# Kernel tuning notes

Measured on AMD Instinct MI355X. Metric: run time of the kernel, lower is better.

The kernel has to match this reference:

```python
"""One inference step of a hybrid diffusion / flow-matching backbone (1 layer).

Layer (shared by context and latent tokens, post-norm DeepNorm, adaLN modulation):
  h   = LN0(x) * (1 + scale1) + shift1            (shift/scale/gate from SiLU(cond) @ w_ada + b_ada)
  one combined input projection h @ w_in -> [ret q | ret k | ret v | ret gate | s5 input]
  head group A: bidirectional multi-scale retention (4 heads, chunkwise recurrent, per-direction decay)
  head group B: bidirectional S5 diagonal SSM (32 groups x 16 channels, 64-dim complex state each) + GLU
  x   = LN1(alpha * x + gate1 * (concat(A, B) @ w_out))
  h   = LN0(x) * (1 + scale2) + shift2
  x   = LN2(alpha * x + gate2 * squared-ReLU MLP(h))
Context tokens use cond = c_ctx and read only context; latent scans start from the final context states.

Inputs:  x_prompt (BATCH, SEQ, D_MODEL), x_sample (DEC_BATCH, DEC_SEQ, D_MODEL),
  state_ret (DEC_BATCH, DEPTH, 2, RET_HEADS, RET_DK, RET_DV),
  state_s5_re / state_s5_im (DEC_BATCH, DEPTH, 2, S5_GROUPS, S5_STATE), c (DEC_BATCH, D_MODEL), c_ctx (D_MODEL,), weights.
Outputs: (y_prompt (BATCH, SEQ, D_MODEL), y_sample (DEC_BATCH, DEC_SEQ, D_MODEL),
  new_state_ret (BATCH, DEPTH, 2, RET_HEADS, RET_DK, RET_DV),
  new_state_s5_re (BATCH, DEPTH, 2, S5_GROUPS, S5_STATE), new_state_s5_im (same)).
Direction axis (size 2): index 0 = forward scan, 1 = backward scan.
"""
import math
import jax, jax.numpy as jnp
from jax import lax
import numpy as np

D_MODEL = 1024
BATCH = 16
SEQ = 256
DEPTH = 1
DEC_BATCH = 4
DEC_SEQ = 2048

GRID_W = 64
MIX_WIDTH = D_MODEL
RET_WIDTH = MIX_WIDTH // 2
RET_HEADS = 4
RET_DK = RET_WIDTH // RET_HEADS
RET_DV = RET_DK
S5_WIDTH = MIX_WIDTH - RET_WIDTH
S5_CH = 16
S5_GROUPS = S5_WIDTH // S5_CH
S5_STATE = 64
D_FF = 4 * D_MODEL
CTX_CHUNK = 64
N_DIR = 2
ALPHA = (2 * DEPTH) ** 0.25
BETA = (8 * DEPTH) ** -0.25
LN_EPS = 1e-5
IN_COLS = 4 * RET_WIDTH + S5_WIDTH


def _norm(x):
    xf = x.astype(jnp.float32)
    mu = jnp.mean(xf, axis=-1, keepdims=True)
    var = jnp.mean(jnp.square(xf - mu), axis=-1, keepdims=True)
    return ((xf - mu) * lax.rsqrt(var + LN_EPS)).astype(x.dtype)


def _ln_affine(x, g, b):
    return (_norm(x).astype(jnp.float32) * g.astype(jnp.float32) + b.astype(jnp.float32)).astype(x.dtype)


def _retention_forward(q, k, v, log_gamma, s0, chunk, n_chunks):
    b, h, _, dk = q.shape
    dv = v.shape[-1]
    qc = q.reshape(b, h, n_chunks, chunk, dk)
    kc = k.reshape(b, h, n_chunks, chunk, dk)
    vc = v.reshape(b, h, n_chunks, chunk, dv)
    pos = jnp.arange(chunk, dtype=jnp.float32)
    lg = log_gamma[:, None]
    rel = pos[:, None] - pos[None, :]
    decay_mat = jnp.where(rel[None] >= 0, jnp.exp(lg[..., None] * jnp.maximum(rel, 0.0)[None]), 0.0)
    scores = jnp.einsum('bhnid,bhnjd->bhnij', qc, kc) * decay_mat[None, :, None]
    o_intra = jnp.einsum('bhnij,bhnje->bhnie', scores, vc)
    k_dec = kc * jnp.exp(lg * (chunk - 1 - pos))[None, :, None, :, None]
    kv = jnp.einsum('bhnjd,bhnje->nbhde', k_dec, vc)
    chunk_decay = jnp.exp(log_gamma * chunk)[None, :, None, None]

    def step(s, kv_n):
        return chunk_decay * s + kv_n, s

    s_final, s_prev = lax.scan(step, s0, kv)
    o_inter = jnp.einsum('bhnid,nbhde->bhnie', qc, s_prev) * jnp.exp(lg * (pos + 1.0))[None, :, None, :, None]
    o = (o_intra + o_inter).reshape(b, h, n_chunks * chunk, dv)
    return o, s_final


def _bidir_retention(q, k, v, log_gamma2, s0_2, chunk, n_chunks):
    flip = lambda t: jnp.flip(t, axis=2)
    o_f, s_f = _retention_forward(q, k, v, log_gamma2[0], s0_2[:, 0], chunk, n_chunks)
    o_b, s_b = _retention_forward(flip(q), flip(k), flip(v), log_gamma2[1], s0_2[:, 1], chunk, n_chunks)
    return o_f + flip(o_b), jnp.stack([s_f, s_b], axis=1)


def _lin_combine(e1, e2):
    a1, x1 = e1
    a2, x2 = e2
    return a1 * a2, a2 * x1 + x2


def _s5_scan(u_c, a_re, a_im, log_dt, b_mat, s0):
    l = u_c.shape[1]
    a = lax.complex(a_re, a_im)
    a_dt = a * jnp.exp(log_dt)[:, None]
    a_bar = jnp.exp(a_dt)
    b_bar = ((a_bar - 1.0) / a)[..., None] * b_mat
    bu = jnp.einsum('gpc,blgc->blgp', b_bar, u_c)
    a_all = jnp.broadcast_to(a_bar, bu.shape)
    _, s = lax.associative_scan(_lin_combine, (a_all, bu), axis=1)
    steps = jnp.arange(1, l + 1, dtype=jnp.float32)[:, None, None]
    s = s + jnp.exp(steps * a_dt[None])[None] * s0[:, None]
    return s, s[:, -1]


def _bidir_s5(u, a_re2, a_im2, log_dt2, b_re, b_im, c_re, c_im, d_skip, s0_re2, s0_im2):
    f32 = lambda t: t.astype(jnp.float32)
    u_c = u.astype(jnp.complex64)
    b_mat = lax.complex(f32(b_re), f32(b_im))
    c_mat = lax.complex(f32(c_re), f32(c_im))
    s0 = lax.complex(f32(s0_re2), f32(s0_im2))
    s_f, fin_f = _s5_scan(u_c, f32(a_re2[0]), f32(a_im2[0]), f32(log_dt2[0]), b_mat, s0[:, 0])
    s_b, fin_b = _s5_scan(jnp.flip(u_c, axis=1), f32(a_re2[1]), f32(a_im2[1]), f32(log_dt2[1]), b_mat, s0[:, 1])
    s = s_f + jnp.flip(s_b, axis=1)
    y = jnp.real(jnp.einsum('gcp,blgp->blgc', c_mat, s)) + f32(d_skip).reshape(S5_GROUPS, S5_CH) * u
    fin = jnp.stack([fin_f, fin_b], axis=1)
    return y, jnp.real(fin), jnp.imag(fin)


def _trunk_layer(x, cond, ret_s0, s5_s0_re, s5_s0_im, chunk, n_chunks,
                 w_ada, b_ada, w_in, ret_decay, s5_a_re, s5_a_im, s5_log_dt,
                 s5_b_re, s5_b_im, s5_c_re, s5_c_im, s5_d, w_glu, b_glu, w_out,
                 ln1_g, ln1_b, w_ff1, b_ff1, w_ff2, b_ff2, ln2_g, ln2_b):
    bsz, l, _ = x.shape
    mod = jax.nn.silu(cond) @ w_ada + b_ada
    sh1, sc1, g1, sh2, sc2, g2 = jnp.split(mod[:, None, :], 6, axis=-1)
    h = _norm(x) * (1.0 + sc1) + sh1
    proj = h @ w_in
    q, k, v, g, u = jnp.split(proj, [RET_WIDTH, 2 * RET_WIDTH, 3 * RET_WIDTH, 4 * RET_WIDTH], axis=-1)
    heads = lambda t: t.reshape(bsz, l, RET_HEADS, RET_DK).transpose(0, 2, 1, 3).astype(jnp.float32)
    o_ret, ret_state = _bidir_retention(heads(q), heads(k) * (RET_DK ** -0.5), heads(v),
                                        jax.nn.log_sigmoid(ret_decay.astype(jnp.float32)),
                                        ret_s0.astype(jnp.float32), chunk, n_chunks)
    o_ret = _norm(o_ret).transpose(0, 2, 1, 3).reshape(bsz, l, RET_WIDTH)
    o_ret = o_ret * jax.nn.silu(g.astype(jnp.float32))
    y, s5_re, s5_im = _bidir_s5(u.reshape(bsz, l, S5_GROUPS, S5_CH).astype(jnp.float32),
                                s5_a_re, s5_a_im, s5_log_dt, s5_b_re, s5_b_im, s5_c_re, s5_c_im,
                                s5_d, s5_s0_re, s5_s0_im)
    y = jax.nn.gelu(y.reshape(bsz, l, S5_WIDTH))
    y = y * jax.nn.sigmoid(y @ w_glu.astype(jnp.float32) + b_glu.astype(jnp.float32))
    mix = jnp.concatenate([o_ret, y], axis=-1).astype(x.dtype) @ w_out
    x = _ln_affine(ALPHA * x + g1 * mix, ln1_g, ln1_b)
    h = _norm(x) * (1.0 + sc2) + sh2
    f = jnp.square(jax.nn.relu(h @ w_ff1 + b_ff1)) @ w_ff2 + b_ff2
    x = _ln_affine(ALPHA * x + g2 * f, ln2_g, ln2_b)
    return x, ret_state, s5_re, s5_im


def setup_inputs(seed: int = 0) -> dict:
    key = jax.random.key(seed)
    ks = jax.random.split(key, 40)
    nrm = lambda i, shape, s: s * jax.random.normal(ks[i], shape, jnp.float32)
    ret_init = jnp.asarray(np.log(2.0 ** (5 + np.arange(RET_HEADS)) - 1.0), jnp.float32)
    a_im_init = jnp.asarray(np.pi * np.arange(S5_STATE), jnp.float32)
    inp = {}
    inp["x_prompt"] = nrm(0, (BATCH, SEQ, D_MODEL), 1.0)
    inp["x_sample"] = nrm(1, (DEC_BATCH, DEC_SEQ, D_MODEL), 1.0)
    inp["state_ret"] = nrm(2, (DEC_BATCH, DEPTH, N_DIR, RET_HEADS, RET_DK, RET_DV), 1.0)
    inp["state_s5_re"] = nrm(3, (DEC_BATCH, DEPTH, N_DIR, S5_GROUPS, S5_STATE), 0.1)
    inp["state_s5_im"] = nrm(4, (DEC_BATCH, DEPTH, N_DIR, S5_GROUPS, S5_STATE), 0.1)
    inp["c"] = nrm(5, (DEC_BATCH, D_MODEL), 1.0)
    inp["c_ctx"] = nrm(6, (D_MODEL,), 1.0)
    inp["w_ada"] = nrm(7, (DEPTH, D_MODEL, 6 * D_MODEL), 0.5 * D_MODEL ** -0.5)
    inp["b_ada"] = nrm(8, (DEPTH, 6 * D_MODEL), 0.02)
    inp["w_in"] = nrm(9, (DEPTH, D_MODEL, IN_COLS), D_MODEL ** -0.5)
    inp["ret_decay"] = ret_init + nrm(10, (DEPTH, N_DIR, RET_HEADS), 0.05)
    inp["s5_a_re"] = -0.5 + nrm(11, (DEPTH, N_DIR, S5_GROUPS, S5_STATE), 0.01)
    inp["s5_a_im"] = a_im_init + nrm(12, (DEPTH, N_DIR, S5_GROUPS, S5_STATE), 0.01)
    inp["s5_log_dt"] = jax.random.uniform(ks[13], (DEPTH, N_DIR, S5_GROUPS), jnp.float32, math.log(1e-3), math.log(1e-1))
    inp["s5_b_re"] = nrm(14, (DEPTH, S5_GROUPS, S5_STATE, S5_CH), (2.0 * S5_CH) ** -0.5)
    inp["s5_b_im"] = nrm(15, (DEPTH, S5_GROUPS, S5_STATE, S5_CH), (2.0 * S5_CH) ** -0.5)
    inp["s5_c_re"] = nrm(16, (DEPTH, S5_GROUPS, S5_CH, S5_STATE), (2.0 * S5_STATE) ** -0.5)
    inp["s5_c_im"] = nrm(17, (DEPTH, S5_GROUPS, S5_CH, S5_STATE), (2.0 * S5_STATE) ** -0.5)
    inp["s5_d"] = nrm(18, (DEPTH, S5_WIDTH), 1.0)
    inp["w_glu"] = nrm(19, (DEPTH, S5_WIDTH, S5_WIDTH), S5_WIDTH ** -0.5)
    inp["b_glu"] = nrm(20, (DEPTH, S5_WIDTH), 0.02)
    inp["w_out"] = nrm(21, (DEPTH, MIX_WIDTH, D_MODEL), BETA * MIX_WIDTH ** -0.5)
    inp["ln1_g"] = 1.0 + nrm(22, (DEPTH, D_MODEL), 0.02)
    inp["ln1_b"] = nrm(23, (DEPTH, D_MODEL), 0.02)
    inp["w_ff1"] = nrm(24, (DEPTH, D_MODEL, D_FF), D_MODEL ** -0.5)
    inp["b_ff1"] = nrm(25, (DEPTH, D_FF), 0.02)
    inp["w_ff2"] = nrm(26, (DEPTH, D_FF, D_MODEL), BETA * D_FF ** -0.5)
    inp["b_ff2"] = nrm(27, (DEPTH, D_MODEL), 0.02)
    inp["ln2_g"] = 1.0 + nrm(28, (DEPTH, D_MODEL), 0.02)
    inp["ln2_b"] = nrm(29, (DEPTH, D_MODEL), 0.02)
    return inp


def reference(x_prompt, x_sample, state_ret, state_s5_re, state_s5_im, c, c_ctx,
              w_ada, b_ada, w_in, ret_decay, s5_a_re, s5_a_im, s5_log_dt,
              s5_b_re, s5_b_im, s5_c_re, s5_c_im, s5_d, w_glu, b_glu, w_out,
              ln1_g, ln1_b, w_ff1, b_ff1, w_ff2, b_ff2, ln2_g, ln2_b):
    n_ctx_chunks = x_prompt.shape[1] // CTX_CHUNK
    rows = x_sample.shape[1] // GRID_W
    bp = x_prompt.shape[0]
    zeros_ret = jnp.zeros((bp, N_DIR, RET_HEADS, RET_DK, RET_DV), jnp.float32)
    zeros_s5 = jnp.zeros((bp, N_DIR, S5_GROUPS, S5_STATE), jnp.float32)
    y_p, y_s = x_prompt, x_sample
    rets, s5rs, s5is = [], [], []
    for layer in range(DEPTH):
        params = (w_ada[layer], b_ada[layer], w_in[layer], ret_decay[layer], s5_a_re[layer], s5_a_im[layer],
                  s5_log_dt[layer], s5_b_re[layer], s5_b_im[layer], s5_c_re[layer], s5_c_im[layer], s5_d[layer],
                  w_glu[layer], b_glu[layer], w_out[layer], ln1_g[layer], ln1_b[layer], w_ff1[layer], b_ff1[layer],
                  w_ff2[layer], b_ff2[layer], ln2_g[layer], ln2_b[layer])
        y_p, r_st, s5_re, s5_im = _trunk_layer(y_p, c_ctx[None, :], zeros_ret, zeros_s5, zeros_s5,
                                               CTX_CHUNK, n_ctx_chunks, *params)
        rets.append(r_st)
        s5rs.append(s5_re)
        s5is.append(s5_im)
        y_s, _, _, _ = _trunk_layer(y_s, c, state_ret[:, layer], state_s5_re[:, layer], state_s5_im[:, layer],
                                    GRID_W, rows, *params)
    new_state_ret = jnp.stack(rets, axis=1)
    new_state_s5_re = jnp.stack(s5rs, axis=1)
    new_state_s5_im = jnp.stack(s5is, axis=1)
    return (y_p, y_s, new_state_ret, new_state_s5_re, new_state_s5_im)
```

## Files before the change

### kernel.hip

```cpp
#include <hip/hip_runtime.h>
#include <cstdio>
#include <cstdint>
namespace pg8 {
#define PG8_LAS __attribute__((address_space(3)))
typedef unsigned short bf16_t;
typedef short bf16x8 __attribute__((ext_vector_type(8)));
typedef float f32x4 __attribute__((ext_vector_type(4)));
typedef unsigned u32x4 __attribute__((ext_vector_type(4)));
constexpr int BM = 256, BK = 64, HALF = 128, HTB = HALF * BK * 2  , STAGE_BYTES = 8 * HTB, NXCD = 8, WGM = 8;

__host__ __device__ __forceinline__ int lds_byte(int r, int c) { const int st = (r >> 4) * 2 + (c >> 5), rr = r & 15, cc = c & 31, ob = rr * 64 + cc * 2; return st * 1024 + (ob ^ (((ob >> 9) & 1) << 5)); }
__host__ __device__ __forceinline__ void stage_rc(int b, int& R, int& C) { const int st = b / 1024, sb = b % 1024, swz = sb ^ (((sb >> 9) & 1) << 5); R = (st >> 1) * 16 + swz / 64; C = (st & 1) * 32 + (swz % 64) / 2; }
__host__ __device__ __forceinline__ int perm32(int rho) { const int n = rho >> 4, i = rho & 15; return 8 * (i >> 2) + 4 * n + (i & 3); }

struct Unit { int pm, pn; };
struct Gemm { const bf16_t* A; const bf16_t* Bt; int M, N, K; };

struct StaticOrder {
    int nM, nN, nwg, G, c;
    __host__ __device__ void init(int M, int N, int G_, int c_) { nM = M / BM; nN = N / BM; nwg = nM * nN; G = G_; c = c_; }
    __host__ __device__ bool next(int i, Unit& u) const {
        const long L = (long)i * G + c; if (L >= nwg) return false;
        int wgid = (int)L; { const int q = nwg / NXCD, r = nwg % NXCD, xcd = wgid % NXCD, off = wgid / NXCD; wgid = (xcd < r ? xcd * (q + 1) : r * (q + 1) + (xcd - r) * q) + off; }
        const int nig = WGM * nN, gid = wgid / nig, fm = gid * WGM, gsz = (nM - fm) < WGM ? (nM - fm) : WGM;
        u.pm = fm + ((wgid % nig) % gsz); u.pn = (wgid % nig) / gsz; return true;
    }
    __device__ __forceinline__ void a_ready(const Unit&) const {}
    __device__ __forceinline__ void done(const Unit&) const {}
};

__device__ __forceinline__ unsigned cvt_pk_bf16(float lo, float hi) { unsigned r; asm volatile("v_cvt_pk_bf16_f32 %0, %1, %2" : "=v"(r) : "v"(lo), "v"(hi)); return r; }
typedef float f32x2 __attribute__((ext_vector_type(2)));
__device__ __forceinline__ f32x2 gelu_pk(f32x2 v) {
    const f32x2 av = __builtin_elementwise_abs(v), d = av * 0.2316418882f + 1.0f;
    f32x2 t; t.x = __builtin_amdgcn_rcpf(d.x); t.y = __builtin_amdgcn_rcpf(d.y);
    f32x2 q = t * 0.5307027145f + (-0.7265760135f); q = q * t + 0.7107068705f; q = q * t + (-0.142248368f); q = q * t + 0.127414796f; q = q * t;
    const f32x2 s = (v * v) * (-0.72134752044f);
    f32x2 e; e.x = __builtin_amdgcn_exp2f(s.x); e.y = __builtin_amdgcn_exp2f(s.y);
    const f32x2 m = v * (q * e), r = v - m;
    f32x2 o; o.x = v.x < 0.f ? m.x : r.x; o.y = v.y < 0.f ? m.y : r.y; return o;
}

template <int ACT  > struct EpiBf16 {
    static constexpr bool PERM = true, AFTER_DRAIN = false; static_assert(ACT == 0 || ACT == 1, "EpiBf16: ACT is 0 (none) or 1 (gelu_pk)");
    bf16_t* O; int ldc; const float* bias; int split_cols; size_t split_stride; float scale0;
    __device__ __forceinline__ void operator()(const f32x4 (&acc)[2][2][4][2], const Unit& u, int wr, int wc, int fr, int fq) const {
        const int row0 = u.pm * BM + wr * 64 + fr; int colt = u.pn * BM; bf16_t* base = O;
        float sc = 1.f; if (split_cols) { const int t = colt / split_cols; base += (size_t)t * split_stride; colt -= t * split_cols; if (t == 0) sc = scale0; }
        const int col0 = colt + wc * 32 + 8 * fq, bcol0 = u.pn * BM + wc * 32 + 8 * fq;
        f32x4 bv[2][2];
#pragma unroll
        for (int bj = 0; bj < 2; ++bj)
#pragma unroll
            for (int n = 0; n < 2; ++n) bv[bj][n] = bias ? *(const f32x4*)(bias + bcol0 + bj * HALF + 4 * n) : (f32x4){0.f, 0.f, 0.f, 0.f};
#pragma unroll
        for (int ai = 0; ai < 2; ++ai)
#pragma unroll
            for (int m = 0; m < 4; ++m) { bf16_t* rowp = base + (size_t)(row0 + ai * HALF + m * 16) * ldc + col0;
#pragma unroll
                for (int bj = 0; bj < 2; ++bj) { f32x4 v0 = acc[ai][bj][m][0] + bv[bj][0], v1 = acc[ai][bj][m][1] + bv[bj][1];
                    if (ACT == 1) { f32x2 a = gelu_pk((f32x2){v0[0], v0[1]}), b = gelu_pk((f32x2){v0[2], v0[3]}), c = gelu_pk((f32x2){v1[0], v1[1]}), d = gelu_pk((f32x2){v1[2], v1[3]});
                        v0 = (f32x4){a.x, a.y, b.x, b.y}; v1 = (f32x4){c.x, c.y, d.x, d.y}; }
                    v0 = v0 * sc; v1 = v1 * sc; u32x4 w; w.x = cvt_pk_bf16(v0[0], v0[1]); w.y = cvt_pk_bf16(v0[2], v0[3]); w.z = cvt_pk_bf16(v1[0], v1[1]); w.w = cvt_pk_bf16(v1[2], v1[3]);
                    *(u32x4*)(rowp + bj * HALF) = w; } }
    }
};
struct EpiSqRelu {
    static constexpr bool PERM = true, AFTER_DRAIN = false;
    bf16_t* O; int ldc; const float* bias;
    __device__ __forceinline__ void operator()(const f32x4 (&acc)[2][2][4][2], const Unit& u, int wr, int wc, int fr, int fq) const {
        const int row0 = u.pm * BM + wr * 64 + fr; const int col0 = u.pn * BM + wc * 32 + 8 * fq;
        f32x4 bv[2][2];
#pragma unroll
        for (int bj = 0; bj < 2; ++bj)
#pragma unroll
            for (int n = 0; n < 2; ++n) bv[bj][n] = *(const f32x4*)(bias + col0 + bj * HALF + 4 * n);
#pragma unroll
        for (int ai = 0; ai < 2; ++ai)
#pragma unroll
            for (int m = 0; m < 4; ++m) { bf16_t* rowp = O + (size_t)(row0 + ai * HALF + m * 16) * ldc + col0;
#pragma unroll
                for (int bj = 0; bj < 2; ++bj) { f32x4 v0 = acc[ai][bj][m][0] + bv[bj][0], v1 = acc[ai][bj][m][1] + bv[bj][1];
#pragma unroll
                    for (int e = 0; e < 4; ++e) { const float a = fmaxf(v0[e], 0.f), b = fmaxf(v1[e], 0.f); v0[e] = a * a; v1[e] = b * b; }
                    u32x4 w; w.x = cvt_pk_bf16(v0[0], v0[1]); w.y = cvt_pk_bf16(v0[2], v0[3]); w.z = cvt_pk_bf16(v1[0], v1[1]); w.w = cvt_pk_bf16(v1[2], v1[3]);
                    *(u32x4*)(rowp + bj * HALF) = w; } }
    }
};
struct EpiGlu {
    static constexpr bool PERM = true, AFTER_DRAIN = false;
    const bf16_t* Y; int ldy; bf16_t* O; int ldo; int ocol0; const float* bias;
    __device__ __forceinline__ void operator()(const f32x4 (&acc)[2][2][4][2], const Unit& u, int wr, int wc, int fr, int fq) const {
        const int row0 = u.pm * BM + wr * 64 + fr; const int col0 = u.pn * BM + wc * 32 + 8 * fq;
        f32x4 bv[2][2];
#pragma unroll
        for (int bj = 0; bj < 2; ++bj)
#pragma unroll
            for (int n = 0; n < 2; ++n) bv[bj][n] = *(const f32x4*)(bias + col0 + bj * HALF + 4 * n);
#pragma unroll
        for (int ai = 0; ai < 2; ++ai)
#pragma unroll
            for (int m = 0; m < 4; ++m) { const size_t row = (size_t)(row0 + ai * HALF + m * 16);
#pragma unroll
                for (int bj = 0; bj < 2; ++bj) { const f32x4 v0 = acc[ai][bj][m][0] + bv[bj][0], v1 = acc[ai][bj][m][1] + bv[bj][1];
                    const u32x4 yv = *(const u32x4*)(Y + row * ldy + col0 + bj * HALF);
                    float y[8]; y[0] = __uint_as_float(yv.x << 16); y[1] = __uint_as_float(yv.x & 0xffff0000u); y[2] = __uint_as_float(yv.y << 16); y[3] = __uint_as_float(yv.y & 0xffff0000u);
                    y[4] = __uint_as_float(yv.z << 16); y[5] = __uint_as_float(yv.z & 0xffff0000u); y[6] = __uint_as_float(yv.w << 16); y[7] = __uint_as_float(yv.w & 0xffff0000u);
                    float o[8];
#pragma unroll
                    for (int e = 0; e < 4; ++e) { o[e] = y[e] / (1.f + __expf(-v0[e])); o[4 + e] = y[4 + e] / (1.f + __expf(-v1[e])); }
                    u32x4 w; w.x = cvt_pk_bf16(o[0], o[1]); w.y = cvt_pk_bf16(o[2], o[3]); w.z = cvt_pk_bf16(o[4], o[5]); w.w = cvt_pk_bf16(o[6], o[7]);
                    *(u32x4*)(O + row * ldo + ocol0 + col0 + bj * HALF) = w; } }
    }
};
struct EpiRes {
    static constexpr bool PERM = false, AFTER_DRAIN = false;
    const float* xlo; const float* xhi; float* Z; const float* bias; const float* mod; int goff; float alpha;
    __device__ __forceinline__ void operator()(const f32x4 (&acc)[2][2][4][2], const Unit& u, int wr, int wc, int fr, int fq) const {
        const int row0 = u.pm * BM + wr * 64 + fr, col0 = u.pn * BM + wc * 32 + 4 * fq;
        const int ci = u.pm < 16 ? 0 : 1 + ((u.pm - 16) >> 3);
        const float* gp = mod + ci * 6144 + goff;
        f32x4 bv[2][2], gv[2][2];
#pragma unroll
        for (int bj = 0; bj < 2; ++bj)
#pragma unroll
            for (int n = 0; n < 2; ++n) { bv[bj][n] = bias ? *(const f32x4*)(bias + col0 + bj * HALF + n * 16) : (f32x4){0.f, 0.f, 0.f, 0.f}; gv[bj][n] = *(const f32x4*)(gp + col0 + bj * HALF + n * 16); }
#pragma unroll
        for (int ai = 0; ai < 2; ++ai)
#pragma unroll
            for (int m = 0; m < 4; ++m) { const int row = row0 + ai * HALF + m * 16;
                const float* xr = (row < 4096 ? xlo + (size_t)row * 1024 : xhi + (size_t)(row - 4096) * 1024) + col0; float* zr = Z + (size_t)row * 1024 + col0;
#pragma unroll
                for (int bj = 0; bj < 2; ++bj)
#pragma unroll
                    for (int n = 0; n < 2; ++n) { const f32x4 xv = *(const f32x4*)(xr + bj * HALF + n * 16);
                        *(f32x4*)(zr + bj * HALF + n * 16) = xv * alpha + gv[bj][n] * (acc[ai][bj][m][n] + bv[bj][n]); } }
    }
};
template <class Epi, class Sched, bool ALIGN_EPI = false, bool SP2 = false>
__device__ __forceinline__ void gemm_phase(PG8_LAS unsigned char* lds, const Gemm g, const Sched& S, const Epi& E) {
    const int tid = threadIdx.x, wid = __builtin_amdgcn_readfirstlane(tid >> 6), lane = tid & 63, wr = wid >> 2, wc = wid & 3, fr = lane & 15, fq = lane >> 4;
    const int K = g.K, nt = K / BK;
    unsigned voffA[2], voffB[2];
#pragma unroll
    for (int i = 0; i < 2; ++i) { int R, C; stage_rc(tid * 16 + i * 8192, R, C); const int Rb = Epi::PERM ? ((R & ~31) + perm32(R & 31)) : R;
        voffA[i] = (unsigned)(R * K + C) * 2u; voffB[i] = (unsigned)(Rb * K + C) * 2u; }
    const size_t kstep = (size_t)(BK * 2);
    const size_t hstep = (size_t)HALF * K * 2;
    const size_t tstep = 2 * hstep;
    const unsigned ldsw = (unsigned)wid * 1024u;
    const int aoff = lds_byte(wr * 64 + fr, fq * 8), boff = lds_byte(wc * 32 + fr, fq * 8);
#define PG8_SA(b, h) (((b) * 2 + (h)) * HTB)
#define PG8_SB(b, h) ((4 + (b) * 2 + (h)) * HTB)
#define PG8_STAGE(bufoff, gbase, voff) do { _Pragma("unroll") for (int _i = 0; _i < 2; ++_i) \
        __builtin_amdgcn_global_load_lds((const unsigned*)((const char*)(gbase) + (voff)[_i]), (PG8_LAS unsigned*)(lds + (bufoff) + ldsw + _i * 8192), 16, 0, 0); } while (0)
#define PG8_LDA(dst, b, h) do { _Pragma("unroll") for (int m = 0; m < 4; ++m) _Pragma("unroll") for (int k = 0; k < 2; ++k) dst[m][k] = *(const PG8_LAS bf16x8*)(lds + PG8_SA(b, h) + aoff + m * 2048 + k * 1024); } while (0)
#define PG8_LDB(dst, b, h) do { _Pragma("unroll") for (int n = 0; n < 2; ++n) _Pragma("unroll") for (int k = 0; k < 2; ++k) dst[n][k] = *(const PG8_LAS bf16x8*)(lds + PG8_SB(b, h) + boff + n * 2048 + k * 1024); } while (0)
#define PG8_MMA(ai, bj, At, Bt) do { __builtin_amdgcn_s_setprio(1); _Pragma("unroll") for (int m = 0; m < 4; ++m) _Pragma("unroll") for (int n = 0; n < 2; ++n) _Pragma("unroll") for (int k = 0; k < 2; ++k) \
        acc[ai][bj][m][n] = __builtin_amdgcn_mfma_f32_16x16x32_bf16(Bt[n][k], At[m][k], acc[ai][bj][m][n], 0, 0, 0); __builtin_amdgcn_s_setprio(0); } while (0)
#define PG8_WAIT_V(n) asm volatile("s_waitcnt vmcnt(" #n ")" ::: "memory")
#define PG8_WAIT_L(n) asm volatile("s_waitcnt lgkmcnt(" #n ")" ::: "memory")
#define PG8_BAR __builtin_amdgcn_s_barrier()
#define PG8_SCHED __builtin_amdgcn_sched_barrier(0)
    Unit cur, nxt; int ui = 0;
    if (!S.next(0, cur)) return;
    f32x4 acc[2][2][4][2];
#pragma unroll
    for (int a = 0; a < 2; ++a)
#pragma unroll
        for (int b = 0; b < 2; ++b)
#pragma unroll
            for (int m = 0; m < 4; ++m)
#pragma unroll
                for (int n = 0; n < 2; ++n) acc[a][b][m][n] = (f32x4){0.f, 0.f, 0.f, 0.f};
    bf16x8 At[4][2], B0[2][2], B1[2][2];
    const char* cA = (const char*)g.A + (size_t)cur.pm * tstep; const char* cB = (const char*)g.Bt + (size_t)cur.pn * tstep;
    S.a_ready(cur);
    if constexpr (SP2) {
        PG8_STAGE(PG8_SB(0, 0), cB, voffB); PG8_STAGE(PG8_SB(0, 1), cB + hstep, voffB); PG8_STAGE(PG8_SA(0, 0), cA, voffA); PG8_STAGE(PG8_SA(0, 1), cA + hstep, voffA);
        if (wr == 1) PG8_BAR;
        PG8_WAIT_V(2); PG8_BAR;
        PG8_STAGE(PG8_SB(1, 0), cB + kstep, voffB); PG8_STAGE(PG8_SA(1, 0), cA + kstep, voffA); PG8_STAGE(PG8_SB(1, 1), cB + hstep + kstep, voffB);
        PG8_WAIT_V(6); PG8_BAR;
    } else {
        PG8_STAGE(PG8_SB(0, 0), cB, voffB); PG8_STAGE(PG8_SA(0, 0), cA, voffA); PG8_STAGE(PG8_SB(0, 1), cB + hstep, voffB); PG8_STAGE(PG8_SA(0, 1), cA + hstep, voffA);
        if (wr == 1) PG8_BAR;
        PG8_WAIT_V(4); PG8_BAR;
        PG8_STAGE(PG8_SB(1, 0), cB + kstep, voffB); PG8_STAGE(PG8_SA(1, 0), cA + kstep, voffA); PG8_STAGE(PG8_SB(1, 1), cB + hstep + kstep, voffB);
        PG8_WAIT_V(6); PG8_BAR;
    }
    for (;;) {
        const bool has_next = S.next(ui + 1, nxt);
        const char* nA = has_next ? (const char*)g.A + (size_t)nxt.pm * tstep : cA; const char* nB = has_next ? (const char*)g.Bt + (size_t)nxt.pn * tstep : cB;
        for (int t = 0; t < nt; t += 2) {
            const bool last = (t == nt - 2);
            const char* a1 = cA + (size_t)(t + 1) * kstep;
            const char* a2 = last ? nA : cA + (size_t)(t + 2) * kstep; const char* b2 = last ? nB : cB + (size_t)(t + 2) * kstep;
            const char* a3 = a2 + kstep; const char* b3 = b2 + kstep;
            if (last && has_next) S.a_ready(nxt);
            if constexpr (SP2) {
            PG8_LDB(B0, 0, 0); PG8_LDB(B1, 0, 1); PG8_SCHED; PG8_LDA(At, 0, 0); PG8_STAGE(PG8_SA(1, 1), a1 + hstep, voffA);
            PG8_WAIT_V(8); PG8_WAIT_L(0); PG8_BAR; PG8_MMA(0, 0, At, B0); PG8_MMA(0, 1, At, B1); PG8_BAR; PG8_SCHED;
            PG8_LDA(At, 0, 1); PG8_STAGE(PG8_SB(0, 0), b2, voffB); PG8_STAGE(PG8_SB(0, 1), b2 + hstep, voffB); PG8_STAGE(PG8_SA(0, 0), a2, voffA);
            PG8_WAIT_V(8); PG8_WAIT_L(0); PG8_BAR; PG8_MMA(1, 0, At, B0); PG8_MMA(1, 1, At, B1); PG8_BAR; PG8_SCHED;
            PG8_LDB(B0, 1, 0); PG8_LDB(B1, 1, 1); PG8_SCHED; PG8_LDA(At, 1, 0); PG8_STAGE(PG8_SA(0, 1), a2 + hstep, voffA);
            PG8_WAIT_V(8); PG8_WAIT_L(0); PG8_BAR; PG8_MMA(0, 0, At, B0); PG8_MMA(0, 1, At, B1); PG8_BAR; PG8_SCHED;
            PG8_LDA(At, 1, 1); PG8_STAGE(PG8_SB(1, 0), b3, voffB); PG8_STAGE(PG8_SB(1, 1), b3 + hstep, voffB); PG8_STAGE(PG8_SA(1, 0), a3, voffA);
            PG8_WAIT_V(8); PG8_WAIT_L(0); PG8_BAR; PG8_MMA(1, 0, At, B0); PG8_MMA(1, 1, At, B1); PG8_BAR; PG8_SCHED;
            } else {
            PG8_LDB(B0, 0, 0); PG8_SCHED; PG8_LDA(At, 0, 0); PG8_STAGE(PG8_SA(1, 1), a1 + hstep, voffA);
            PG8_WAIT_L(8); PG8_BAR; PG8_WAIT_L(0); PG8_MMA(0, 0, At, B0); PG8_BAR; PG8_SCHED;
            PG8_LDB(B1, 0, 1); PG8_STAGE(PG8_SB(0, 0), b2, voffB);
            PG8_BAR; PG8_WAIT_L(0); PG8_MMA(0, 1, At, B1); PG8_BAR;
            PG8_LDA(At, 0, 1); PG8_STAGE(PG8_SA(0, 0), a2, voffA);
            PG8_BAR; PG8_WAIT_L(0); PG8_MMA(1, 0, At, B0); PG8_BAR; PG8_SCHED;
            PG8_STAGE(PG8_SB(0, 1), b2 + hstep, voffB);
            PG8_WAIT_V(6); PG8_BAR; PG8_MMA(1, 1, At, B1); PG8_BAR;
            PG8_LDB(B0, 1, 0); PG8_SCHED; PG8_LDA(At, 1, 0); PG8_STAGE(PG8_SA(0, 1), a2 + hstep, voffA);
            PG8_WAIT_L(8); PG8_BAR; PG8_WAIT_L(0); PG8_MMA(0, 0, At, B0); PG8_BAR; PG8_SCHED;
            PG8_LDB(B1, 1, 1); PG8_STAGE(PG8_SB(1, 0), b3, voffB);
            PG8_BAR; PG8_WAIT_L(0); PG8_MMA(0, 1, At, B1); PG8_BAR;
            PG8_LDA(At, 1, 1); PG8_STAGE(PG8_SA(1, 0), a3, voffA);
            PG8_BAR; PG8_WAIT_L(0); PG8_MMA(1, 0, At, B0); PG8_BAR; PG8_SCHED;
            PG8_STAGE(PG8_SB(1, 1), b3 + hstep, voffB);
            PG8_WAIT_V(6); PG8_BAR; PG8_MMA(1, 1, At, B1); PG8_BAR;
            }
        }
        if constexpr (ALIGN_EPI) { if (wr == 0) PG8_BAR; }
        if constexpr (!Epi::AFTER_DRAIN) { E(acc, cur, wr, wc, fr, fq); S.done(cur); }
        if (!has_next) break;
#pragma unroll
        for (int a = 0; a < 2; ++a)
#pragma unroll
            for (int b = 0; b < 2; ++b)
#pragma unroll
                for (int m = 0; m < 4; ++m)
#pragma unroll
                    for (int n = 0; n < 2; ++n) acc[a][b][m][n] = (f32x4){0.f, 0.f, 0.f, 0.f};
        cur = nxt; cA = nA; cB = nB; ++ui;
        if constexpr (ALIGN_EPI) { if (wr == 1) PG8_BAR; }
    }
    PG8_WAIT_V(0);
    if constexpr (!ALIGN_EPI) { if (wr == 0) PG8_BAR; }
    PG8_BAR;
    if constexpr (Epi::AFTER_DRAIN) { E.fused(acc, cur, wr, wc, fr, fq, lds, wid, lane); S.done(cur); }
#undef PG8_SA
#undef PG8_SB
#undef PG8_STAGE
#undef PG8_LDA
#undef PG8_LDB
#undef PG8_MMA
#undef PG8_WAIT_V
#undef PG8_WAIT_L
#undef PG8_BAR
#undef PG8_SCHED
}
}
#ifndef PG8_SP2
#define PG8_SP2 true
#endif
#ifndef PG8_ALIGN
#define PG8_ALIGN true
#endif
constexpr int NWAVES = 8;
constexpr int D = 1024, NTOK = 12288, NCTX = 4096, INC = 2560, FF = 4096, SW = 512;
constexpr int N_RET_UNITS = 192;
constexpr int N_S5_TASKS = 192 * 32;
constexpr float LN_EPS = 1e-5f;
constexpr float ALPHA = 1.18920711500272f;
constexpr float KSCALE = 0.08838834764831845f;
constexpr float LOG2E = 1.4426950408889634f;

constexpr size_t MiB = 1u << 20;
constexpr size_t WS_CTL = 0, CTL_ZERO_BYTES = 64 * 1024;
constexpr size_t WS_MOD = 1 * MiB;
constexpr size_t WS_ABAR = 2 * MiB, WS_AT = WS_ABAR + 64 * 1024, WS_BTAB = WS_ABAR + 128 * 1024, WS_CTAB = WS_ABAR + 512 * 1024;
constexpr size_t WS_WIN = 4 * MiB, WS_WGLU = 9 * MiB, WS_WOUT = 10 * MiB, WS_WFF1 = 12 * MiB, WS_WFF2 = 20 * MiB;
constexpr size_t WS_H = 28 * MiB;
constexpr size_t WS_X1 = 52 * MiB;
constexpr size_t WS_PROJ = 100 * MiB;
constexpr size_t WS_KV = 160 * MiB;
constexpr size_t WS_E = 176 * MiB;
constexpr size_t WS_MIX = 184 * MiB;
constexpr size_t WS_YG = 208 * MiB;
constexpr size_t WS_FFH = 100 * MiB;
constexpr size_t WS_END = 220 * MiB;
constexpr int CW_BAR = 4096;

constexpr int RING_BYTES = 131072, LDSCTL_OFF = RING_BYTES, MISC_OFF = LDSCTL_OFF + 320, LDS_BYTES = 147456;

#define GAS __attribute__((address_space(1)))
#define LAS __attribute__((address_space(3)))
typedef unsigned short bf16;
typedef unsigned v4u __attribute__((ext_vector_type(4)));
typedef float f32x4 __attribute__((ext_vector_type(4)));
typedef float f32x2 __attribute__((ext_vector_type(2)));
typedef short bf16x8 __attribute__((ext_vector_type(8)));
#define LDS_WAIT() asm volatile("s_waitcnt lgkmcnt(0)" ::: "memory")
__device__ __forceinline__ unsigned f2bf(float f) { unsigned u = __builtin_bit_cast(unsigned, f); return (u + 0x7fffu + ((u >> 16) & 1u)) >> 16; }
__device__ __forceinline__ unsigned pk2(float lo, float hi) { return f2bf(lo) | (f2bf(hi) << 16); }
__device__ __forceinline__ float bf2f(unsigned short b) { return __uint_as_float((unsigned)b << 16); }
__device__ __forceinline__ float bflo(unsigned w) { return __uint_as_float(w << 16); }
__device__ __forceinline__ float bfhi(unsigned w) { return __uint_as_float(w & 0xffff0000u); }

#define XB_TMO      128
#define XB_XCNT(j)  (256  + 64 * (j))
#define XB_XSUB(j)  (1280 + 64 * (j))
#define XB_XGEN(j)  (2304 + 64 * (j))
#define XB_TOP      3328
#define XB_TOPGEN   3392
#define XCD_BAR_WORDS 3456
#define XB_SPIN_CAP (1u << 18)
__device__ __forceinline__ unsigned xb_ld(unsigned* p)              { return __hip_atomic_load(p, __ATOMIC_RELAXED, __HIP_MEMORY_SCOPE_AGENT); }
__device__ __forceinline__ unsigned xb_add(unsigned* p, unsigned v) { return __hip_atomic_fetch_add(p, v, __ATOMIC_RELAXED, __HIP_MEMORY_SCOPE_AGENT); }
__device__ __forceinline__ unsigned xb_xcc_id() { return (unsigned)__builtin_amdgcn_s_getreg((3 << 11) | 20) & 0xFu; }
#define XB_SPIN(cond, bar) do { unsigned _sp = 0; while (cond) { __builtin_amdgcn_s_sleep(1); \
    if ((++_sp & 255u) == 0u) { if (xb_ld(&(bar)[XB_TMO])) break; if (_sp > XB_SPIN_CAP) { atomicAdd(&(bar)[XB_TMO], 1u); break; } } } } while (0)
struct XcdBarrier { unsigned* bar; unsigned x; volatile LAS unsigned* st; };
__device__ __forceinline__ XcdBarrier xcd_barrier_post(unsigned* bar, volatile LAS unsigned* st) {
    XcdBarrier b; b.bar = bar; b.x = xb_xcc_id(); b.st = st;
    if (threadIdx.x == 0) (void)xb_add(&bar[XB_XCNT(b.x)], 1u);
    return b;
}
__device__ __forceinline__ void xcd_barrier_complete(unsigned* bar, unsigned x, unsigned& nloc, unsigned& nx) {
    const unsigned G = gridDim.x * gridDim.y * gridDim.z;
    unsigned sum, cnt, mine, sp = 0u;
    for (;;) {
        sum = 0u; cnt = 0u; mine = 0u;
#pragma unroll
        for (unsigned j = 0; j < 16; ++j) { const unsigned c = xb_ld(&bar[XB_XCNT(j)]); sum += c; cnt += (c > 0u) ? 1u : 0u; mine = (j == x) ? c : mine; }
        if (sum == G) break;
        __builtin_amdgcn_s_sleep(1);
        if ((++sp & 255u) == 0u) { if (xb_ld(&bar[XB_TMO])) break; if (sp > XB_SPIN_CAP) { atomicAdd(&bar[XB_TMO], 1u); break; } }
    }
    nloc = mine > 0u ? mine : 1u; nx = cnt > 0u ? cnt : 1u;
}
__device__ __forceinline__ void xcd_barrier(const XcdBarrier& b) {
    asm volatile("s_waitcnt vmcnt(0)" ::: "memory");
    __syncthreads();
    if (threadIdx.x == 0) {
        unsigned* bar = b.bar;
        __builtin_amdgcn_s_waitcnt(0);
        unsigned nloc = b.st[0], nx = b.st[1];
        if (nloc == 0u) { xcd_barrier_complete(bar, b.x, nloc, nx); b.st[0] = nloc; b.st[1] = nx; }
        const unsigned old = xb_add(&bar[XB_XSUB(b.x)], 1u);
        const unsigned gen = old / nloc;
        if (old + 1u == (gen + 1u) * nloc) {
            __builtin_amdgcn_fence(__ATOMIC_RELEASE, "agent");
            asm volatile("s_waitcnt vmcnt(0)" ::: "memory");
            const unsigned og = xb_add(&bar[XB_TOP], 1u);
            const unsigned tg = og / nx;
            if (og + 1u == (tg + 1u) * nx) xb_add(&bar[XB_TOPGEN], 1u);
            else XB_SPIN(xb_ld(&bar[XB_TOPGEN]) == tg, bar);
            __builtin_amdgcn_fence(__ATOMIC_ACQUIRE, "agent");
            xb_add(&bar[XB_XGEN(b.x)], 1u);
            asm volatile("s_waitcnt vmcnt(0)" ::: "memory");
        } else {
            XB_SPIN(xb_ld(&bar[XB_XGEN(b.x)]) == gen, bar);
            __builtin_amdgcn_fence(__ATOMIC_ACQUIRE, "agent");
            asm volatile("s_waitcnt vmcnt(0)" ::: "memory");
        }
    }
    __syncthreads();
}

__device__ __forceinline__ float wave_sum(float v) {
#pragma unroll
    for (int o = 1; o < 64; o <<= 1) v += __shfl_xor(v, o);
    return v;
}
__device__ __forceinline__ float sum16(float v) {
    v += __shfl_xor(v, 1); v += __shfl_xor(v, 2); v += __shfl_xor(v, 4); v += __shfl_xor(v, 8); return v;
}
__device__ __forceinline__ float siluf(float v) { return v / (1.f + __expf(-v)); }
__device__ __forceinline__ float gelu_tanh(float x) {
    const float z = 0.7978845608028654f * (x + 0.044715f * x * x * x);
    const float t = 1.f - 2.f / (__expf(2.f * z) + 1.f);
    return 0.5f * x * (1.f + t);
}
__device__ __forceinline__ float log2_sigmoid(float x) { return -log1pf(expf(-x)) * LOG2E; }
__device__ __forceinline__ bf16x8 zero8() { return (bf16x8){0, 0, 0, 0, 0, 0, 0, 0}; }

__device__ __forceinline__ void p0_transpose_item(const float* W, int K, int N, bf16* WT, LAS float* scr, int item, int lane, int s0, int s1, float s) {
    const int nblk = N / 32, kb = item / nblk, nb = item % nblk, k0 = 64 * kb, n0 = 32 * nb;
    const float mul = (n0 >= s0 && n0 < s1) ? s : 1.f;
#pragma unroll 8
    for (int i = 0; i < 32; ++i) { const int kk = 2 * i + (lane >> 5); scr[kk * 33 + (lane & 31)] = W[(size_t)(k0 + kk) * N + n0 + (lane & 31)] * mul; }
    LDS_WAIT(); asm volatile("" ::: "memory");
    const int c = lane & 7;
#pragma unroll
    for (int j = 0; j < 4; ++j) { const int n = (lane >> 3) + 8 * j; const LAS float* sp = scr + (8 * c) * 33 + n;
        v4u o; o.x = pk2(sp[0 * 33], sp[1 * 33]); o.y = pk2(sp[2 * 33], sp[3 * 33]); o.z = pk2(sp[4 * 33], sp[5 * 33]); o.w = pk2(sp[6 * 33], sp[7 * 33]);
        *(GAS v4u*)(WT + (size_t)(n0 + n) * K + k0 + 8 * c) = o; }
    LDS_WAIT(); asm volatile("" ::: "memory");
}
__device__ __forceinline__ void p0_mod_item(LAS unsigned char* lds, int item, int tid, const float* c_ctx, const float* c, const float* w_ada, const float* b_ada, float* mod) {
    LAS float* sc = (LAS float*)lds; LAS float* red = (LAS float*)(lds + 20480);
    for (int i = tid; i < 5 * 1024; i += 512) { const int ci = i >> 10, k = i & 1023; const float v = (ci == 0) ? c_ctx[k] : c[(ci - 1) * 1024 + k]; sc[i] = siluf(v); }
    __syncthreads();
    const int col = tid & 31, kg = tid >> 5, n0 = item * 32;
    float acc[5] = {0.f, 0.f, 0.f, 0.f, 0.f};
#pragma unroll 16
    for (int kk = 0; kk < 64; ++kk) { const int k = kg * 64 + kk; const float w = w_ada[(size_t)k * 6144 + n0 + col];
#pragma unroll
        for (int ci = 0; ci < 5; ++ci) acc[ci] += sc[ci * 1024 + k] * w; }
#pragma unroll
    for (int ci = 0; ci < 5; ++ci) red[(kg * 5 + ci) * 32 + col] = acc[ci];
    __syncthreads();
    if (tid < 160) { const int ci = tid >> 5, c2 = tid & 31; float s = b_ada[n0 + c2];
#pragma unroll
        for (int g = 0; g < 16; ++g) s += red[(g * 5 + ci) * 32 + c2];
        mod[ci * 6144 + n0 + c2] = s; }
    __syncthreads();
}
__device__ __forceinline__ void p0_tab_item(int idx, const float* a_re, const float* a_im, const float* log_dt, const float* b_re, const float* b_im, f32x2* abar, f32x2* at, bf16* btab) {
    const int dir = idx >> 11, g = (idx >> 6) & 31, p = idx & 63;
    const double are = (double)a_re[idx], aim = (double)a_im[idx], dt = exp((double)log_dt[dir * 32 + g]);
    const double x = are * dt, y = aim * dt;
    const double ex = exp(x), br = ex * cos(y), bi = ex * sin(y);
    const double e64 = exp(64.0 * x);
    abar[idx] = (f32x2){(float)br, (float)bi};
    at[idx] = (f32x2){(float)(e64 * cos(64.0 * y)), (float)(e64 * sin(64.0 * y))};
    const double nr = br - 1.0, ni = bi, den = are * are + aim * aim;
    const float cr = (float)((nr * are + ni * aim) / den), cim = (float)((ni * are - nr * aim) / den);
    const float* pre = b_re + (g * 64 + p) * 16; const float* pim = b_im + (g * 64 + p) * 16;
    bf16* rre = btab + (size_t)((g * 2 + dir) * 128 + p) * 16; bf16* rim = btab + (size_t)((g * 2 + dir) * 128 + 64 + p) * 16;
#pragma unroll
    for (int c = 0; c < 16; ++c) { const float r = pre[c], i = pim[c]; rre[c] = (bf16)f2bf(cr * r - cim * i); rim[c] = (bf16)f2bf(cr * i + cim * r); }
}

__device__ __forceinline__ void row_load(const float* xrow, int lane, f32x4 (&v)[4]) {
    const GAS f32x4* xr = (const GAS f32x4*)xrow + lane;
#pragma unroll
    for (int j = 0; j < 4; ++j) v[j] = xr[64 * j];
}
__device__ __forceinline__ void row_norm(f32x4 (&v)[4]) {
    float s = 0.f;
#pragma unroll
    for (int j = 0; j < 4; ++j) s += (v[j].x + v[j].y) + (v[j].z + v[j].w);
    const float mean = wave_sum(s) * (1.f / D); float s2 = 0.f;
#pragma unroll
    for (int j = 0; j < 4; ++j) { v[j] = v[j] - mean; s2 += (v[j].x * v[j].x + v[j].y * v[j].y) + (v[j].z * v[j].z + v[j].w * v[j].w); }
    const float rstd = 1.f / sqrtf(wave_sum(s2) * (1.f / D) + LN_EPS);
#pragma unroll
    for (int j = 0; j < 4; ++j) v[j] = v[j] * rstd;
}
__device__ __forceinline__ void row_mod_store(const f32x4 (&v)[4], const float* sh, const float* scl, bf16* orow, int lane) {
    GAS unsigned long long* o8 = (GAS unsigned long long*)orow + lane;
#pragma unroll
    for (int j = 0; j < 4; ++j) { const f32x4 a = *((const GAS f32x4*)sh + lane + 64 * j), b = *((const GAS f32x4*)scl + lane + 64 * j);
        const f32x4 r = v[j] * (b + 1.f) + a;
        o8[64 * j] = (unsigned long long)pk2(r.x, r.y) | ((unsigned long long)pk2(r.z, r.w) << 32); }
}
__device__ __forceinline__ int cond_of_row(int m) { return m < NCTX ? 0 : 1 + ((m - NCTX) >> 11); }

struct RetUnit { int b, h, sc, row0, lu; bool ctx; };
__device__ __forceinline__ RetUnit ret_unit(int u) {
    RetUnit r; r.ctx = u < 64;
    if (r.ctx) { r.b = u >> 2; r.h = u & 3; r.sc = 0; r.row0 = r.b * 256; r.lu = 0; }
    else { const int lu = u - 64; r.lu = lu; r.b = lu >> 5; r.h = (lu >> 3) & 3; r.sc = lu & 7; r.row0 = NCTX + r.b * 2048 + r.sc * 256; }
    return r;
}
#define MFMA16(a, b, c) __builtin_amdgcn_mfma_f32_16x16x32_bf16((a), (b), (c), 0, 0, 0)

__device__ __forceinline__ void ret_states_unit(LAS unsigned char* lds, int u, int tid, const bf16* proj, const float* ret_decay, float* kvws, float* out_state) {
    const int lane = tid & 63, w = __builtin_amdgcn_readfirstlane(tid >> 6), fr = lane & 15, fq = lane >> 4;
    const RetUnit U = ret_unit(u);
    const float lgf = log2_sigmoid(ret_decay[U.h]), lgb = log2_sigmoid(ret_decay[4 + U.h]);
    LAS bf16* Vt = (LAS bf16*)lds; LAS bf16* Kft = (LAS bf16*)(lds + 18432); LAS bf16* Kbt = (LAS bf16*)(lds + 36864);
    f32x4 acc[2][8];
#pragma unroll
    for (int a = 0; a < 2; ++a)
#pragma unroll
        for (int c = 0; c < 8; ++c) acc[a][c] = (f32x4){0.f, 0.f, 0.f, 0.f};
    const int dir = w >> 2, dvb = (w & 3) * 32;
    for (int sl = 0; sl < 4; ++sl) {
        __syncthreads();
#pragma unroll
        for (int i = 0; i < 2; ++i) { const int idx = tid + 512 * i, tt = idx & 63, ch = idx >> 6, tl = 64 * sl + tt;
            const bf16* rp = proj + (size_t)(U.row0 + tl) * INC + U.h * 128 + ch * 8;
            const v4u kv = *(const GAS v4u*)(rp + 512), vv = *(const GAS v4u*)(rp + 1024);
            const float wf = exp2f((float)(255 - tl) * lgf), wb = exp2f((float)tl * lgb);
            const unsigned kw[4] = {kv.x, kv.y, kv.z, kv.w}, vw[4] = {vv.x, vv.y, vv.z, vv.w};
#pragma unroll
            for (int e = 0; e < 4; ++e) { const int r0 = (ch * 8 + 2 * e) * 72 + tt, r1 = r0 + 72;
                Vt[r0] = (bf16)(vw[e] & 0xffffu); Vt[r1] = (bf16)(vw[e] >> 16);
                const float k0 = bflo(kw[e]), k1 = bfhi(kw[e]);
                Kft[r0] = (bf16)f2bf(k0 * wf); Kft[r1] = (bf16)f2bf(k1 * wf); Kbt[r0] = (bf16)f2bf(k0 * wb); Kbt[r1] = (bf16)f2bf(k1 * wb); } }
        __syncthreads();
        const LAS bf16* Kt = dir ? Kbt : Kft;
        bf16x8 af[2][2];
#pragma unroll
        for (int rb = 0; rb < 2; ++rb)
#pragma unroll
            for (int ks = 0; ks < 2; ++ks) af[rb][ks] = *(const LAS bf16x8*)(Vt + (dvb + 16 * rb + fr) * 72 + 32 * ks + 8 * fq);
#pragma unroll
        for (int cb = 0; cb < 8; ++cb)
#pragma unroll
            for (int ks = 0; ks < 2; ++ks) { const bf16x8 bfr = *(const LAS bf16x8*)(Kt + (16 * cb + fr) * 72 + 32 * ks + 8 * fq);
#pragma unroll
                for (int rb = 0; rb < 2; ++rb) acc[rb][cb] = MFMA16(af[rb][ks], bfr, acc[rb][cb]); }
    }
    if (U.ctx) { float* o = out_state + (size_t)((U.b * 2 + dir) * 4 + U.h) * 16384;
#pragma unroll
        for (int rb = 0; rb < 2; ++rb)
#pragma unroll
            for (int cb = 0; cb < 8; ++cb) *(GAS f32x4*)(o + (16 * cb + fr) * 128 + dvb + 16 * rb + 4 * fq) = acc[rb][cb]; }
    else { float* o = kvws + ((size_t)U.lu * 2 + dir) * 16384;
#pragma unroll
        for (int rb = 0; rb < 2; ++rb)
#pragma unroll
            for (int cb = 0; cb < 8; ++cb)
#pragma unroll
                for (int r = 0; r < 4; ++r) o[(dvb + 16 * rb + 4 * fq + r) * 128 + 16 * cb + fr] = acc[rb][cb][r]; }
}

__device__ __forceinline__ bf16x8 scale8(bf16x8 q, float s) {
    bf16x8 r;
#pragma unroll
    for (int e = 0; e < 8; ++e) r[e] = (short)f2bf(bf2f((unsigned short)q[e]) * s);
    return r;
}
__device__ __forceinline__ void ret_out_unit(LAS unsigned char* lds, int u, int tid, const bf16* proj, const float* ret_decay, const float* kvws, const float* state_ret, bf16* mix) {
    const int lane = tid & 63, w = __builtin_amdgcn_readfirstlane(tid >> 6), fr = lane & 15, fq = lane >> 4;
    const RetUnit U = ret_unit(u);
    const float lgf = log2_sigmoid(ret_decay[U.h]), lgb = log2_sigmoid(ret_decay[4 + U.h]);
    LAS bf16* Ks = (LAS bf16*)lds;
    LAS bf16* Vt = (LAS bf16*)(lds + 17408);
    LAS bf16* Ps = (LAS bf16*)(lds + 35840 + w * 4608);
    bf16x8 qf[2][4];
#pragma unroll
    for (int rb = 0; rb < 2; ++rb)
#pragma unroll
        for (int ks = 0; ks < 4; ++ks) qf[rb][ks] = *(const GAS bf16x8*)(proj + (size_t)(U.row0 + 32 * w + 16 * rb + fr) * INC + U.h * 128 + 32 * ks + 8 * fq);
    f32x4 o[2][8];
#pragma unroll
    for (int a = 0; a < 2; ++a)
#pragma unroll
        for (int c = 0; c < 8; ++c) o[a][c] = (f32x4){0.f, 0.f, 0.f, 0.f};
    for (int j = 0; j < 4; ++j) {
        __syncthreads();
#pragma unroll
        for (int i = 0; i < 2; ++i) { const int idx = tid + 512 * i;
            { const int r = idx >> 4, ch = idx & 15;
              *(LAS v4u*)(Ks + r * 136 + ch * 8) = *(const GAS v4u*)(proj + (size_t)(U.row0 + 64 * j + r) * INC + 512 + U.h * 128 + ch * 8); }
            { const int tt = idx & 63, ch = idx >> 6;
              const v4u vv = *(const GAS v4u*)(proj + (size_t)(U.row0 + 64 * j + tt) * INC + 1024 + U.h * 128 + ch * 8);
              const unsigned vw[4] = {vv.x, vv.y, vv.z, vv.w};
#pragma unroll
              for (int e = 0; e < 4; ++e) { Vt[(ch * 8 + 2 * e) * 72 + tt] = (bf16)(vw[e] & 0xffffu); Vt[(ch * 8 + 2 * e + 1) * 72 + tt] = (bf16)(vw[e] >> 16); } } }
        __syncthreads();
#pragma unroll
        for (int cb = 0; cb < 4; ++cb) {
            bf16x8 kf[4];
#pragma unroll
            for (int ks = 0; ks < 4; ++ks) kf[ks] = *(const LAS bf16x8*)(Ks + (16 * cb + fr) * 136 + 32 * ks + 8 * fq);
#pragma unroll
            for (int rb = 0; rb < 2; ++rb) { f32x4 s = (f32x4){0.f, 0.f, 0.f, 0.f};
#pragma unroll
                for (int ks = 0; ks < 4; ++ks) s = MFMA16(qf[rb][ks], kf[ks], s);
#pragma unroll
                for (int r = 0; r < 4; ++r) { const int d = (32 * w + 16 * rb + 4 * fq + r) - (64 * j + 16 * cb + fr);
                    const float dec = d > 0 ? exp2f((float)d * lgf) : (d < 0 ? exp2f((float)(-d) * lgb) : 2.f);
                    Ps[(16 * rb + 4 * fq + r) * 72 + 16 * cb + fr] = (bf16)f2bf(s[r] * dec); } } }
        LDS_WAIT();
        bf16x8 pf[2][2];
#pragma unroll
        for (int rb = 0; rb < 2; ++rb)
#pragma unroll
            for (int ks = 0; ks < 2; ++ks) pf[rb][ks] = *(const LAS bf16x8*)(Ps + (16 * rb + fr) * 72 + 32 * ks + 8 * fq);
#pragma unroll
        for (int cb = 0; cb < 8; ++cb)
#pragma unroll
            for (int ks = 0; ks < 2; ++ks) { const bf16x8 vf = *(const LAS bf16x8*)(Vt + (16 * cb + fr) * 72 + 32 * ks + 8 * fq);
#pragma unroll
                for (int rb = 0; rb < 2; ++rb) o[rb][cb] = MFMA16(pf[rb][ks], vf, o[rb][cb]); }
    }
    if (!U.ctx) {
        for (int dir = 0; dir < 2; ++dir) {
            const float lg = dir ? lgb : lgf;
            float rs[2];
#pragma unroll
            for (int rb = 0; rb < 2; ++rb) { const int i = 32 * w + 16 * rb + fr; rs[rb] = exp2f((float)(dir ? (256 - i) : (i + 1)) * lg); }
            for (int s2 = 0; s2 < 2; ++s2) {
                __syncthreads();
                { const int dv = tid >> 2, q4 = tid & 3, dk0 = 64 * s2 + 16 * q4;
                  float a[16];
#pragma unroll
                  for (int e = 0; e < 16; ++e) a[e] = 0.f;
                  const int lub = U.lu & ~7;
                  const int lo = dir ? U.sc + 1 : 0, hi = dir ? 8 : U.sc;
                  for (int s = lo; s < hi; ++s) { const float wgt = exp2f(256.f * (float)(dir ? (s - U.sc - 1) : (U.sc - 1 - s)) * lg);
                      const float* p = kvws + ((size_t)(lub + s) * 2 + dir) * 16384 + dv * 128 + dk0;
#pragma unroll
                      for (int e4 = 0; e4 < 4; ++e4) { const f32x4 t = *(const GAS f32x4*)(p + 4 * e4); a[4 * e4] += wgt * t.x; a[4 * e4 + 1] += wgt * t.y; a[4 * e4 + 2] += wgt * t.z; a[4 * e4 + 3] += wgt * t.w; } }
                  { const float wgt0 = exp2f(256.f * (float)(dir ? (7 - U.sc) : U.sc) * lg);
                    const float* s0p = state_ret + (size_t)((U.b * 2 + dir) * 4 + U.h) * 16384 + dv;
#pragma unroll
                    for (int e = 0; e < 16; ++e) a[e] += wgt0 * s0p[(dk0 + e) * 128]; }
                  v4u w0, w1; w0.x = pk2(a[0], a[1]); w0.y = pk2(a[2], a[3]); w0.z = pk2(a[4], a[5]); w0.w = pk2(a[6], a[7]);
                  w1.x = pk2(a[8], a[9]); w1.y = pk2(a[10], a[11]); w1.z = pk2(a[12], a[13]); w1.w = pk2(a[14], a[15]);
                  *(LAS v4u*)(Vt + dv * 72 + 16 * q4) = w0; *(LAS v4u*)(Vt + dv * 72 + 16 * q4 + 8) = w1; }
                __syncthreads();
                bf16x8 qs[2][2];
#pragma unroll
                for (int rb = 0; rb < 2; ++rb) { qs[rb][0] = scale8(s2 ? qf[rb][2] : qf[rb][0], rs[rb]); qs[rb][1] = scale8(s2 ? qf[rb][3] : qf[rb][1], rs[rb]); }
#pragma unroll
                for (int cb = 0; cb < 8; ++cb)
#pragma unroll
                    for (int ks = 0; ks < 2; ++ks) { const bf16x8 vf = *(const LAS bf16x8*)(Vt + (16 * cb + fr) * 72 + 32 * ks + 8 * fq);
#pragma unroll
                        for (int rb = 0; rb < 2; ++rb) o[rb][cb] = MFMA16(qs[rb][ks], vf, o[rb][cb]); }
            }
        }
    }
#pragma unroll
    for (int rb = 0; rb < 2; ++rb)
#pragma unroll
        for (int r = 0; r < 4; ++r) {
            float s = 0.f;
#pragma unroll
            for (int cb = 0; cb < 8; ++cb) s += o[rb][cb][r];
            const float mean = sum16(s) * (1.f / 128.f); float q = 0.f;
#pragma unroll
            for (int cb = 0; cb < 8; ++cb) { const float d = o[rb][cb][r] - mean; q += d * d; }
            const float rstd = 1.f / sqrtf(sum16(q) * (1.f / 128.f) + LN_EPS);
            const size_t tok = (size_t)(U.row0 + 32 * w + 16 * rb + 4 * fq + r);
            const bf16* gp = proj + tok * INC + 1536 + U.h * 128 + fr; bf16* mp = mix + tok * D + U.h * 128 + fr;
#pragma unroll
            for (int cb = 0; cb < 8; ++cb) { const float g = bf2f(gp[16 * cb]); mp[16 * cb] = (bf16)f2bf((o[rb][cb][r] - mean) * rstd * siluf(g)); }
        }
}

struct S5Ptrs { const bf16* proj; const f32x2* abar; const f32x2* at; const bf16* btab; const bf16* ctab; f32x2* E; const float* s0_re; const float* s0_im; const float* dskip; bf16* yg; float* out_re; float* out_im; };
__device__ __forceinline__ void s5_task(const bool fin, LAS unsigned char* wl, int task, int lane, const S5Ptrs& P) {
    constexpr bool FINAL = true;
    const int crow = task >> 5, g = task & 31, fr = lane & 15, fq = lane >> 4;
    const bool ctx = crow < 64;
    const int b = ctx ? (crow >> 2) : ((crow - 64) >> 5), n = ctx ? (crow & 3) : ((crow - 64) & 31), nc = ctx ? 4 : 32, crow0 = crow - n;
    const int tok0 = crow * 64;
    LAS float* bu = (LAS float*)wl;
    LAS bf16* sb = (LAS bf16*)(wl + 8448);
    f32x4 yacc[4];
#pragma unroll
    for (int i = 0; i < 4; ++i) yacc[i] = (f32x4){0.f, 0.f, 0.f, 0.f};
    bf16x8 cf[4];
    if (FINAL) {
#pragma unroll
        for (int ks = 0; ks < 4; ++ks) cf[ks] = *(const GAS bf16x8*)(P.ctab + (size_t)(g * 16 + fr) * 128 + 32 * ks + 8 * fq);
    }
#pragma unroll
    for (int dir = 0; dir < 2; ++dir) {
        const int ti = (dir * 32 + g) * 64 + lane;
        const f32x2 ab = P.abar[ti];
        float sre = 0.f, sim = 0.f;
        if (FINAL) {
            const f32x2 A = P.at[ti];
            if (fin && !ctx) { const int si = ((b * 2 + dir) * 32 + g) * 64 + lane; sre = P.s0_re[si]; sim = P.s0_im[si]; }
            const f32x2* ep = P.E + ((size_t)(crow0 * 32 + g) * 2 + dir) * 64 + lane;
            f32x2 e[32];
#pragma unroll
            for (int j = 0; j < 32; ++j) e[j] = (j < nc) ? ep[(size_t)j * 4096] : (f32x2){0.f, 0.f};
#pragma unroll
            for (int jj = 0; jj < 32; ++jj) { const int j = dir ? 31 - jj : jj;
                const bool use = fin && (dir ? (j < nc && j > n) : (j < n));
                if (use) { const float nr = A.x * sre - A.y * sim + e[j].x, ni = A.x * sim + A.y * sre + e[j].y; sre = nr; sim = ni; } }
        }
        bf16x8 bfg[8];
#pragma unroll
        for (int cb = 0; cb < 8; ++cb) bfg[cb] = fq < 2 ? *(const GAS bf16x8*)(P.btab + (size_t)((g * 2 + dir) * 128 + cb * 16 + fr) * 16 + 8 * fq) : zero8();
#pragma unroll
        for (int si = 0; si < 4; ++si) {
            const int sub = dir ? 3 - si : si;
            const bf16x8 ua = fq < 2 ? *(const GAS bf16x8*)(P.proj + (size_t)(tok0 + 16 * sub + fr) * INC + 2048 + g * 16 + 8 * fq) : zero8();
#pragma unroll
            for (int cb = 0; cb < 8; ++cb) { const f32x4 a = MFMA16(ua, bfg[cb], ((f32x4){0.f, 0.f, 0.f, 0.f}));
#pragma unroll
                for (int r = 0; r < 4; ++r) bu[(4 * fq + r) * 132 + cb * 16 + fr] = a[r]; }
            LDS_WAIT();
            for (int i = 0; i < 16; ++i) { const int t = dir ? 15 - i : i;
                const float bre = bu[t * 132 + lane], bim = bu[t * 132 + 64 + lane];
                const float nr = ab.x * sre - ab.y * sim + bre, ni = ab.x * sim + ab.y * sre + bim; sre = nr; sim = ni;
                if (FINAL) { sb[t * 136 + lane] = (bf16)f2bf(sre); sb[t * 136 + 64 + lane] = (bf16)f2bf(sim); } }
            if (FINAL) {
                LDS_WAIT();
#pragma unroll
                for (int ks = 0; ks < 4; ++ks) { const bf16x8 sa = *(const LAS bf16x8*)(sb + fr * 136 + 32 * ks + 8 * fq); yacc[sub] = MFMA16(sa, cf[ks], yacc[sub]); }
            }
            LDS_WAIT();
        }
        if (!fin) P.E[((size_t)(crow * 32 + g) * 2 + dir) * 64 + lane] = (f32x2){sre, sim};
        else if (ctx && (dir ? n == 0 : n == nc - 1)) { const int oi = ((b * 2 + dir) * 32 + g) * 64 + lane; P.out_re[oi] = sre; P.out_im[oi] = sim; }
    }
    if (fin) {
        const float dsk = P.dskip[g * 16 + fr];
#pragma unroll
        for (int sub = 0; sub < 4; ++sub)
#pragma unroll
            for (int r = 0; r < 4; ++r) { const size_t tok = (size_t)(tok0 + 16 * sub + 4 * fq + r);
                const float uu = bf2f(P.proj[tok * INC + 2048 + g * 16 + fr]);
                P.yg[tok * SW + g * 16 + fr] = (bf16)f2bf(gelu_tanh(yacc[sub][r] + dsk * uu)); }
    }
}

struct Args { const float* in[30]; float* out; unsigned char* ws; };
__global__ void __launch_bounds__(NWAVES * 64, 2) fwd_kernel(Args args) {
    extern __shared__ __attribute__((aligned(16))) unsigned char lds_raw[];
    LAS unsigned char* lds = (LAS unsigned char*)lds_raw;
    volatile LAS unsigned* MISC = (volatile LAS unsigned*)(lds + MISC_OFF);
    const int tid = threadIdx.x, lane = tid & 63, wave = __builtin_amdgcn_readfirstlane(tid >> 6);
    const int G = gridDim.x, bid = blockIdx.x;
    const int gw = bid * NWAVES + wave, NGW = G * NWAVES;
    unsigned char* ws = args.ws;
    for (int u = tid; u < (LDS_BYTES - LDSCTL_OFF) / 4; u += NWAVES * 64) ((LAS unsigned*)(lds + LDSCTL_OFF))[u] = 0u;
    __syncthreads();
    XcdBarrier bar = xcd_barrier_post((unsigned*)(ws + WS_CTL) + CW_BAR, MISC + 8);

    const float* x_prompt = args.in[0]; const float* x_sample = args.in[1]; const float* state_ret = args.in[2];
    const float* state_s5_re = args.in[3]; const float* state_s5_im = args.in[4]; const float* c_lat = args.in[5]; const float* c_ctx = args.in[6];
    const float* w_ada = args.in[7]; const float* b_ada = args.in[8]; const float* w_in = args.in[9]; const float* ret_decay = args.in[10];
    const float* s5_a_re = args.in[11]; const float* s5_a_im = args.in[12]; const float* s5_log_dt = args.in[13];
    const float* s5_b_re = args.in[14]; const float* s5_b_im = args.in[15]; const float* s5_c_re = args.in[16]; const float* s5_c_im = args.in[17];
    const float* s5_d = args.in[18]; const float* w_glu = args.in[19]; const float* b_glu = args.in[20]; const float* w_out = args.in[21];
    const float* ln1_g = args.in[22]; const float* ln1_b = args.in[23]; const float* w_ff1 = args.in[24]; const float* b_ff1 = args.in[25];
    const float* w_ff2 = args.in[26]; const float* b_ff2 = args.in[27]; const float* ln2_g = args.in[28]; const float* ln2_b = args.in[29];
    float* out = args.out;
    float* out_y = out;
    float* out_state = out + (size_t)NTOK * D;
    float* out_s5re = out_state + (size_t)16 * 2 * 4 * 128 * 128;
    float* out_s5im = out_s5re + 16 * 2 * 32 * 64;

    float* mod = (float*)(ws + WS_MOD);
    f32x2* abar = (f32x2*)(ws + WS_ABAR); f32x2* atab = (f32x2*)(ws + WS_AT); bf16* btab = (bf16*)(ws + WS_BTAB); bf16* ctab = (bf16*)(ws + WS_CTAB);
    bf16* WinT = (bf16*)(ws + WS_WIN); bf16* WgluT = (bf16*)(ws + WS_WGLU); bf16* WoutT = (bf16*)(ws + WS_WOUT); bf16* Wff1T = (bf16*)(ws + WS_WFF1); bf16* Wff2T = (bf16*)(ws + WS_WFF2);
    bf16* H = (bf16*)(ws + WS_H); float* X1 = (float*)(ws + WS_X1); bf16* PROJ = (bf16*)(ws + WS_PROJ); float* KV = (float*)(ws + WS_KV);
    f32x2* E = (f32x2*)(ws + WS_E); bf16* MIX = (bf16*)(ws + WS_MIX); bf16* YG = (bf16*)(ws + WS_YG); bf16* FFH = (bf16*)(ws + WS_FFH);

    {
        for (int it = bid; it < 192; it += G) p0_mod_item(lds, it, tid, c_ctx, c_lat, w_ada, b_ada, mod);
        {
            const int t0 = bid * 512 + tid, TT = G * 512;
            for (int i = t0; i < 4096; i += TT) p0_tab_item(i, s5_a_re, s5_a_im, s5_log_dt, s5_b_re, s5_b_im, abar, atab, btab);
            for (int i = t0; i < 32768; i += TT) { const int gc = i >> 6, p = i & 63; ctab[gc * 128 + p] = (bf16)f2bf(s5_c_re[i]); ctab[gc * 128 + 64 + p] = (bf16)f2bf(-s5_c_im[i]); }
        }
        __syncthreads();
        LAS float* scr = (LAS float*)(lds + wave * 16384);
        constexpr int I_IN = (D / 64) * (INC / 32), I_GLU = (SW / 64) * (SW / 32), I_OUT = (D / 64) * (D / 32), I_F1 = (D / 64) * (FF / 32), I_F2 = (FF / 64) * (D / 32);
        constexpr int NITEMS = I_IN + I_GLU + I_OUT + I_F1 + I_F2;
        for (int it = gw; it < NITEMS; it += NGW) {
            int r = it;
            if (r < I_IN) { p0_transpose_item(w_in, D, INC, WinT, scr, r, lane, 512, 1024, KSCALE); continue; } r -= I_IN;
            if (r < I_GLU) { p0_transpose_item(w_glu, SW, SW, WgluT, scr, r, lane, 0, 0, 1.f); continue; } r -= I_GLU;
            if (r < I_OUT) { p0_transpose_item(w_out, D, D, WoutT, scr, r, lane, 0, 0, 1.f); continue; } r -= I_OUT;
            if (r < I_F1) { p0_transpose_item(w_ff1, D, FF, Wff1T, scr, r, lane, 0, 0, 1.f); continue; } r -= I_F1;
            p0_transpose_item(w_ff2, FF, D, Wff2T, scr, r, lane, 0, 0, 1.f);
        }
    }
    xcd_barrier(bar);

    for (int m = gw; m < NTOK; m += NGW) {
        const float* xr = m < NCTX ? x_prompt + (size_t)m * D : x_sample + (size_t)(m - NCTX) * D;
        const float* mp = mod + cond_of_row(m) * 6144;
        f32x4 v[4]; row_load(xr, lane, v); row_norm(v); row_mod_store(v, mp, mp + 1024, H + (size_t)m * D, lane);
    }
    xcd_barrier(bar);

    {
        pg8::Gemm g{H, WinT, NTOK, INC, D}; pg8::StaticOrder S; S.init(NTOK, INC, G, bid);
        pg8::EpiBf16<0> Ep{PROJ, INC, nullptr, 0, 0, 1.f};
        pg8::gemm_phase<pg8::EpiBf16<0>, pg8::StaticOrder, PG8_ALIGN, PG8_SP2>(lds, g, S, Ep);
    }
    xcd_barrier(bar);

    S5Ptrs SP{PROJ, abar, atab, btab, ctab, E, state_s5_re, state_s5_im, s5_d, YG, out_s5re, out_s5im};
    for (int u = bid; u < N_RET_UNITS; u += G) ret_states_unit(lds, u, tid, PROJ, ret_decay, KV, out_state);
    __syncthreads();
    for (int t = gw; t < N_S5_TASKS; t += NGW) s5_task(false, lds + wave * 12800, t, lane, SP);
    xcd_barrier(bar);

    for (int u = bid; u < N_RET_UNITS; u += G) ret_out_unit(lds, u, tid, PROJ, ret_decay, KV, state_ret, MIX);
    __syncthreads();
    for (int t = gw; t < N_S5_TASKS; t += NGW) s5_task(true, lds + wave * 12800, t, lane, SP);
    xcd_barrier(bar);

    {
        pg8::Gemm g{YG, WgluT, NTOK, SW, SW}; pg8::StaticOrder S; S.init(NTOK, SW, G, bid);
        pg8::EpiGlu Ep{YG, SW, MIX, D, 512, b_glu};
        pg8::gemm_phase<pg8::EpiGlu, pg8::StaticOrder, PG8_ALIGN, PG8_SP2>(lds, g, S, Ep);
    }
    xcd_barrier(bar);

    {
        pg8::Gemm g{MIX, WoutT, NTOK, D, D}; pg8::StaticOrder S; S.init(NTOK, D, G, bid);
        pg8::EpiRes Ep{x_prompt, x_sample, out_y, nullptr, mod, 2048, ALPHA};
        pg8::gemm_phase<pg8::EpiRes, pg8::StaticOrder, PG8_ALIGN, PG8_SP2>(lds, g, S, Ep);
    }
    xcd_barrier(bar);

    for (int m = gw; m < NTOK; m += NGW) {
        const float* mp = mod + cond_of_row(m) * 6144;
        f32x4 v[4]; row_load(out_y + (size_t)m * D, lane, v); row_norm(v);
        GAS f32x4* xo = (GAS f32x4*)(X1 + (size_t)m * D) + lane;
#pragma unroll
        for (int j = 0; j < 4; ++j) { v[j] = v[j] * *((const GAS f32x4*)ln1_g + lane + 64 * j) + *((const GAS f32x4*)ln1_b + lane + 64 * j); xo[64 * j] = v[j]; }
        row_norm(v); row_mod_store(v, mp + 3072, mp + 4096, H + (size_t)m * D, lane);
    }
    xcd_barrier(bar);

    {
        pg8::Gemm g{H, Wff1T, NTOK, FF, D}; pg8::StaticOrder S; S.init(NTOK, FF, G, bid);
        pg8::EpiSqRelu Ep{FFH, FF, b_ff1};
        pg8::gemm_phase<pg8::EpiSqRelu, pg8::StaticOrder, PG8_ALIGN, PG8_SP2>(lds, g, S, Ep);
    }
    xcd_barrier(bar);

    {
        pg8::Gemm g{FFH, Wff2T, NTOK, D, FF}; pg8::StaticOrder S; S.init(NTOK, D, G, bid);
        pg8::EpiRes Ep{X1, X1 + (size_t)NCTX * D, out_y, b_ff2, mod, 5120, ALPHA};
        pg8::gemm_phase<pg8::EpiRes, pg8::StaticOrder, PG8_ALIGN, PG8_SP2>(lds, g, S, Ep);
    }
    xcd_barrier(bar);

    for (int m = gw; m < NTOK; m += NGW) {
        f32x4 v[4]; row_load(out_y + (size_t)m * D, lane, v); row_norm(v);
        GAS f32x4* yo = (GAS f32x4*)(out_y + (size_t)m * D) + lane;
#pragma unroll
        for (int j = 0; j < 4; ++j) yo[64 * j] = v[j] * *((const GAS f32x4*)ln2_g + lane + 64 * j) + *((const GAS f32x4*)ln2_b + lane + 64 * j);
    }
}

extern "C" void kernel_launch(void* const* d_in, const int* in_sizes, int n_in, void* d_out, int out_size, void* d_ws, size_t ws_size, hipStream_t stream) {
    static int grid = 0;
    if (grid == 0) {
        if (n_in != 30 || ws_size < WS_END) { fprintf(stderr, "kernel_launch: built for 30 inputs and >= %zu bytes of workspace; got n_in %d, ws %zu; nothing launched\n", (size_t)WS_END, n_in, ws_size); grid = -1; return; }
        int dev = 0, cus = 0, per_cu = 0;
        if (hipGetDevice(&dev) != hipSuccess || hipDeviceGetAttribute(&cus, hipDeviceAttributeMultiprocessorCount, dev) != hipSuccess) { fprintf(stderr, "kernel_launch: device query failed\n"); grid = -1; return; }
        if (hipFuncSetAttribute((const void*)fwd_kernel, hipFuncAttributeMaxDynamicSharedMemorySize, LDS_BYTES) != hipSuccess) { fprintf(stderr, "kernel_launch: hipFuncSetAttribute failed\n"); grid = -1; return; }
        if (hipOccupancyMaxActiveBlocksPerMultiprocessor(&per_cu, (const void*)fwd_kernel, NWAVES * 64, LDS_BYTES) != hipSuccess || per_cu < 1) {
            fprintf(stderr, "kernel_launch: occupancy query reports %d workgroups per CU; nothing launched\n", per_cu); (void)hipGetLastError(); grid = -1; return; }
        grid = cus;
    }
    if (grid < 0) return;
    (void)hipMemsetAsync((char*)d_ws + WS_CTL, 0, CTL_ZERO_BYTES, stream);
    Args a{};
    for (int i = 0; i < 30; ++i) a.in[i] = (const float*)d_in[i];
    a.out = (float*)d_out; a.ws = (unsigned char*)d_ws;
    hipLaunchKernelGGL(fwd_kernel, dim3(grid), dim3(NWAVES * 64), LDS_BYTES, stream, a);
}
```

Measured before the change: 637.3 us.

## Recast S5 scan as chunked Toeplitz MFMA with precomputed kernels, fuse retention/S5 phases

Replaces the per-wave S5 recurrence tasks with a chunked formulation. A new precompute stage builds per-group Toeplitz intra-chunk kernels (TZY) and state-injection weights (WE) from A, B, C and D powers. A short 16-step-stride carry scan then runs in LDS, and the outputs come from MFMA against these tables, removing one S5 pass and a global barrier. Retention KV is stored as bf16, global loads are prefetched into registers, and the GLU GEMM overlaps ret_out by assigning it to the spare workgroups. It also hardcodes a 256-CU grid split and adds bf16 precision loss in the kernels.

```diff
diff --git a/kernel.hip b/kernel.hip
--- a/kernel.hip
+++ b/kernel.hip
@@ -139,7 +139,8 @@
 };
 template <class Epi, class Sched, bool ALIGN_EPI = false, bool SP2 = false>
 __device__ __forceinline__ void gemm_phase(PG8_LAS unsigned char* lds, const Gemm g, const Sched& S, const Epi& E) {
-    const int tid = threadIdx.x, wid = __builtin_amdgcn_readfirstlane(tid >> 6), lane = tid & 63, wr = wid >> 2, wc = wid & 3, fr = lane & 15, fq = lane >> 4;
+    int tid_ = threadIdx.x; asm volatile("" : "+v"(tid_));
+    const int tid = tid_, wid = __builtin_amdgcn_readfirstlane(tid >> 6), lane = tid & 63, wr = wid >> 2, wc = wid & 3, fr = lane & 15, fq = lane >> 4;
     const int K = g.K, nt = K / BK;
     unsigned voffA[2], voffB[2];
 #pragma unroll
@@ -265,7 +266,7 @@
 constexpr int NWAVES = 8;
 constexpr int D = 1024, NTOK = 12288, NCTX = 4096, INC = 2560, FF = 4096, SW = 512;
 constexpr int N_RET_UNITS = 192;
-constexpr int N_S5_TASKS = 192 * 32;
+constexpr int N_S5_ITEMS = 192;
 constexpr float LN_EPS = 1e-5f;
 constexpr float ALPHA = 1.18920711500272f;
 constexpr float KSCALE = 0.08838834764831845f;
@@ -284,10 +285,13 @@
 constexpr size_t WS_MIX = 184 * MiB;
 constexpr size_t WS_YG = 208 * MiB;
 constexpr size_t WS_FFH = 100 * MiB;
-constexpr size_t WS_END = 220 * MiB;
+constexpr size_t WS_TZY = 220 * MiB;
+constexpr size_t WS_WE = 228 * MiB;
+constexpr size_t WS_END = 232 * MiB;
 constexpr int CW_BAR = 4096;
 
-constexpr int RING_BYTES = 131072, LDSCTL_OFF = RING_BYTES, MISC_OFF = LDSCTL_OFF + 320, LDS_BYTES = 147456;
+constexpr int RING_BYTES = 131072, S5_LDS_BYTES = 2 * 128 * 528, LDSCTL_OFF = S5_LDS_BYTES, MISC_OFF = LDSCTL_OFF + 320, LDS_BYTES = 147456;
+static_assert(S5_LDS_BYTES >= RING_BYTES && MISC_OFF + 128 <= LDS_BYTES, "LDS map");
 
 #define GAS __attribute__((address_space(1)))
 #define LAS __attribute__((address_space(3)))
@@ -297,8 +301,10 @@
 typedef float f32x2 __attribute__((ext_vector_type(2)));
 typedef short bf16x8 __attribute__((ext_vector_type(8)));
 #define LDS_WAIT() asm volatile("s_waitcnt lgkmcnt(0)" ::: "memory")
-__device__ __forceinline__ unsigned f2bf(float f) { unsigned u = __builtin_bit_cast(unsigned, f); return (u + 0x7fffu + ((u >> 16) & 1u)) >> 16; }
-__device__ __forceinline__ unsigned pk2(float lo, float hi) { return f2bf(lo) | (f2bf(hi) << 16); }
+typedef __bf16 bf16x2_t __attribute__((ext_vector_type(2)));
+__device__ __forceinline__ unsigned pk2(float lo, float hi) { unsigned r; asm("v_cvt_pk_bf16_f32 %0, %1, %2" : "=v"(r) : "v"(lo), "v"(hi)); return r; }
+__device__ __forceinline__ unsigned f2bf(float f) { return pk2(f, f) & 0xffffu; }
+__device__ __forceinline__ unsigned pk2c(float lo, float hi) { const f32x2 v = {lo, hi}; const bf16x2_t b = __builtin_convertvector(v, bf16x2_t); return __builtin_bit_cast(unsigned, b); }
 __device__ __forceinline__ float bf2f(unsigned short b) { return __uint_as_float((unsigned)b << 16); }
 __device__ __forceinline__ float bflo(unsigned w) { return __uint_as_float(w << 16); }
 __device__ __forceinline__ float bfhi(unsigned w) { return __uint_as_float(w & 0xffff0000u); }
@@ -413,20 +419,89 @@
         mod[ci * 6144 + n0 + c2] = s; }
     __syncthreads();
 }
-__device__ __forceinline__ void p0_tab_item(int idx, const float* a_re, const float* a_im, const float* log_dt, const float* b_re, const float* b_im, f32x2* abar, f32x2* at, bf16* btab) {
-    const int dir = idx >> 11, g = (idx >> 6) & 31, p = idx & 63;
-    const double are = (double)a_re[idx], aim = (double)a_im[idx], dt = exp((double)log_dt[dir * 32 + g]);
-    const double x = are * dt, y = aim * dt;
-    const double ex = exp(x), br = ex * cos(y), bi = ex * sin(y);
-    const double e64 = exp(64.0 * x);
-    abar[idx] = (f32x2){(float)br, (float)bi};
-    at[idx] = (f32x2){(float)(e64 * cos(64.0 * y)), (float)(e64 * sin(64.0 * y))};
-    const double nr = br - 1.0, ni = bi, den = are * are + aim * aim;
-    const float cr = (float)((nr * are + ni * aim) / den), cim = (float)((ni * are - nr * aim) / den);
-    const float* pre = b_re + (g * 64 + p) * 16; const float* pim = b_im + (g * 64 + p) * 16;
-    bf16* rre = btab + (size_t)((g * 2 + dir) * 128 + p) * 16; bf16* rim = btab + (size_t)((g * 2 + dir) * 128 + 64 + p) * 16;
-#pragma unroll
-    for (int c = 0; c < 16; ++c) { const float r = pre[c], i = pim[c]; rre[c] = (bf16)f2bf(cr * r - cim * i); rim[c] = (bf16)f2bf(cr * i + cim * r); }
+__device__ __forceinline__ void p0_s5tab_item(LAS unsigned char* lds, int g, int dir, int tid, const float* a_re, const float* a_im, const float* log_dt, const float* b_re, const float* b_im,
+                                              const float* c_re, const float* c_im, const float* dskip, f32x2* a16, bf16* tzy, bf16* we) {
+    LAS f32x2* Cc = (LAS f32x2*)lds;
+    LAS f32x2* BB = (LAS f32x2*)(lds + 8192);
+    LAS f32x2* PW = (LAS f32x2*)(lds + 24576);
+    LAS float* KK = (LAS float*)(lds + 33280);
+    LAS float* K0 = (LAS float*)(lds + 54016);
+    LAS float* DS = (LAS float*)(lds + 55296);
+    if (tid < 128) {
+        const int od = tid >> 6, d = od ? 1 - dir : dir, p = tid & 63, idx = (d * 32 + g) * 64 + p;
+        const double are = (double)a_re[idx], aim = (double)a_im[idx], dt = exp((double)log_dt[d * 32 + g]);
+        const double x = are * dt, y = aim * dt, ex = exp(x), br = ex * cos(y), bi = ex * sin(y);
+        if (od == 0) { double pr = 1.0, pi = 0.0;
+            for (int l = 0; l <= 16; ++l) { PW[l * 64 + p] = (f32x2){(float)pr, (float)pi}; const double nr = pr * br - pi * bi, ni = pr * bi + pi * br; pr = nr; pi = ni; }
+            a16[idx] = PW[16 * 64 + p]; }
+        const double nr = br - 1.0, ni = bi, den = are * are + aim * aim;
+        const float cr = (float)((nr * are + ni * aim) / den), cim = (float)((ni * are - nr * aim) / den);
+        const float* pre = b_re + (g * 64 + p) * 16; const float* pim = b_im + (g * 64 + p) * 16;
+#pragma unroll
+        for (int c = 0; c < 16; ++c) { const float r = pre[c], i = pim[c]; BB[(od * 64 + p) * 16 + c] = (f32x2){cr * r - cim * i, cr * i + cim * r}; }
+    }
+    for (int i = tid; i < 1024; i += 512) Cc[i] = (f32x2){c_re[g * 1024 + i], c_im[g * 1024 + i]};
+    if (tid >= 128 && tid < 144) DS[tid - 128] = dskip[g * 16 + tid - 128];
+    __syncthreads();
+    {
+        const int l = tid >> 5, c = (tid >> 1) & 15, hf = tid & 1;
+        float acc[8];
+#pragma unroll
+        for (int e = 0; e < 8; ++e) acc[e] = 0.f;
+        for (int p = 0; p < 64; ++p) { const f32x2 cc = Cc[c * 64 + p], pw = PW[l * 64 + p];
+            const float gr = cc.x * pw.x - cc.y * pw.y, gi = cc.x * pw.y + cc.y * pw.x;
+#pragma unroll
+            for (int e = 0; e < 8; ++e) { const f32x2 bb = BB[p * 16 + 8 * hf + e]; acc[e] += gr * bb.x - gi * bb.y; } }
+#pragma unroll
+        for (int e = 0; e < 8; ++e) KK[l * 324 + c * 20 + 8 * hf + e] = acc[e];
+        if (l == 0) {
+#pragma unroll
+            for (int e = 0; e < 8; ++e) acc[e] = 0.f;
+            for (int p = 0; p < 64; ++p) { const f32x2 cc = Cc[c * 64 + p];
+#pragma unroll
+                for (int e = 0; e < 8; ++e) { const f32x2 bb = BB[(64 + p) * 16 + 8 * hf + e]; acc[e] += cc.x * bb.x - cc.y * bb.y; } }
+#pragma unroll
+            for (int e = 0; e < 8; ++e) K0[c * 20 + 8 * hf + e] = acc[e];
+        }
+    }
+    __syncthreads();
+    bf16* tz = tzy + (size_t)g * 256 * 512; bf16* wo = we + (size_t)g * 256 * 256;
+    for (int q = tid; q < 4096; q += 512) {
+        const int m = q & 15, n = q >> 4, t = n >> 4, c = n & 15;
+        const bool mine = dir ? (m > t) : (m <= t);
+        if (mine) {
+            const int l = dir ? m - t : t - m;
+            f32x4 v[4];
+#pragma unroll
+            for (int e = 0; e < 4; ++e) v[e] = *(const LAS f32x4*)(KK + l * 324 + c * 20 + 4 * e);
+            if (m == t) {
+#pragma unroll
+                for (int e = 0; e < 4; ++e) v[e] = v[e] + *(const LAS f32x4*)(K0 + c * 20 + 4 * e);
+                const float dsk = DS[c];
+#pragma unroll
+                for (int e = 0; e < 4; ++e) { if (c == 4 * e) v[e].x += dsk; if (c == 4 * e + 1) v[e].y += dsk; if (c == 4 * e + 2) v[e].z += dsk; if (c == 4 * e + 3) v[e].w += dsk; } }
+            v4u w0, w1; w0.x = pk2(v[0].x, v[0].y); w0.y = pk2(v[0].z, v[0].w); w0.z = pk2(v[1].x, v[1].y); w0.w = pk2(v[1].z, v[1].w);
+            w1.x = pk2(v[2].x, v[2].y); w1.y = pk2(v[2].z, v[2].w); w1.z = pk2(v[3].x, v[3].y); w1.w = pk2(v[3].z, v[3].w);
+            *(GAS v4u*)(tz + (size_t)n * 512 + 16 * m) = w0; *(GAS v4u*)(tz + (size_t)n * 512 + 16 * m + 8) = w1;
+        }
+    }
+    for (int v = tid; v < 256 * 16; v += 512) {
+        const int n = v >> 4, j0 = (v & 15) * 8, t = n >> 4, c = n & 15, im = j0 >> 6, p0 = j0 & 63, l = dir ? 16 - t : t + 1; float o[8];
+#pragma unroll
+        for (int e = 0; e < 8; ++e) { const f32x2 cc = Cc[c * 64 + p0 + e], pw = PW[l * 64 + p0 + e];
+            o[e] = im ? -(cc.x * pw.y + cc.y * pw.x) : (cc.x * pw.x - cc.y * pw.y); }
+        v4u w; w.x = pk2(o[0], o[1]); w.y = pk2(o[2], o[3]); w.z = pk2(o[4], o[5]); w.w = pk2(o[6], o[7]);
+        *(GAS v4u*)(tz + (size_t)n * 512 + 256 + 128 * dir + j0) = w;
+    }
+    for (int v = tid; v < 128 * 32; v += 512) {
+        const int nn = v >> 5, k0 = (v & 31) * 8, im = nn >> 6, p = nn & 63, m = k0 >> 4, c0 = k0 & 15, l = dir ? m : 15 - m; float o[8];
+        const f32x2 pw = PW[l * 64 + p];
+#pragma unroll
+        for (int e = 0; e < 8; ++e) { const f32x2 bb = BB[p * 16 + c0 + e]; o[e] = im ? (pw.x * bb.y + pw.y * bb.x) : (pw.x * bb.x - pw.y * bb.y); }
+        v4u w; w.x = pk2(o[0], o[1]); w.y = pk2(o[2], o[3]); w.z = pk2(o[4], o[5]); w.w = pk2(o[6], o[7]);
+        *(GAS v4u*)(wo + (size_t)(128 * dir + nn) * 256 + k0) = w;
+    }
+    __syncthreads();
 }
 
 __device__ __forceinline__ void row_load(const float* xrow, int lane, f32x4 (&v)[4]) {
@@ -463,7 +538,7 @@
 }
 #define MFMA16(a, b, c) __builtin_amdgcn_mfma_f32_16x16x32_bf16((a), (b), (c), 0, 0, 0)
 
-__device__ __forceinline__ void ret_states_unit(LAS unsigned char* lds, int u, int tid, const bf16* proj, const float* ret_decay, float* kvws, float* out_state) {
+__device__ __forceinline__ void ret_states_unit(LAS unsigned char* lds, int u, int tid, const bf16* proj, const float* ret_decay, bf16* kvws, float* out_state) {
     const int lane = tid & 63, w = __builtin_amdgcn_readfirstlane(tid >> 6), fr = lane & 15, fq = lane >> 4;
     const RetUnit U = ret_unit(u);
     const float lgf = log2_sigmoid(ret_decay[U.h]), lgb = log2_sigmoid(ret_decay[4 + U.h]);
@@ -473,55 +548,59 @@
     for (int a = 0; a < 2; ++a)
 #pragma unroll
         for (int c = 0; c < 8; ++c) acc[a][c] = (f32x4){0.f, 0.f, 0.f, 0.f};
-    const int dir = w >> 2, dvb = (w & 3) * 32;
+    const int dir = w >> 2, dkb = (w & 3) * 32;
+    v4u kreg[2], vreg[2];
+#define R1_LOAD(sl) do { _Pragma("unroll") for (int i = 0; i < 2; ++i) { const int idx = tid + 512 * i, tt = idx & 63, ch = idx >> 6; \
+        const bf16* rp = proj + (size_t)(U.row0 + 64 * (sl) + tt) * INC + U.h * 128 + ch * 8; kreg[i] = *(const GAS v4u*)(rp + 512); vreg[i] = *(const GAS v4u*)(rp + 1024); } } while (0)
+    R1_LOAD(0);
     for (int sl = 0; sl < 4; ++sl) {
         __syncthreads();
 #pragma unroll
         for (int i = 0; i < 2; ++i) { const int idx = tid + 512 * i, tt = idx & 63, ch = idx >> 6, tl = 64 * sl + tt;
-            const bf16* rp = proj + (size_t)(U.row0 + tl) * INC + U.h * 128 + ch * 8;
-            const v4u kv = *(const GAS v4u*)(rp + 512), vv = *(const GAS v4u*)(rp + 1024);
-            const float wf = exp2f((float)(255 - tl) * lgf), wb = exp2f((float)tl * lgb);
-            const unsigned kw[4] = {kv.x, kv.y, kv.z, kv.w}, vw[4] = {vv.x, vv.y, vv.z, vv.w};
+            const float wf = __builtin_amdgcn_exp2f((float)(255 - tl) * lgf), wb = __builtin_amdgcn_exp2f((float)tl * lgb);
+            const unsigned kw[4] = {kreg[i].x, kreg[i].y, kreg[i].z, kreg[i].w}, vw[4] = {vreg[i].x, vreg[i].y, vreg[i].z, vreg[i].w};
 #pragma unroll
             for (int e = 0; e < 4; ++e) { const int r0 = (ch * 8 + 2 * e) * 72 + tt, r1 = r0 + 72;
                 Vt[r0] = (bf16)(vw[e] & 0xffffu); Vt[r1] = (bf16)(vw[e] >> 16);
                 const float k0 = bflo(kw[e]), k1 = bfhi(kw[e]);
                 Kft[r0] = (bf16)f2bf(k0 * wf); Kft[r1] = (bf16)f2bf(k1 * wf); Kbt[r0] = (bf16)f2bf(k0 * wb); Kbt[r1] = (bf16)f2bf(k1 * wb); } }
         __syncthreads();
+        if (sl < 3) R1_LOAD(sl + 1);
         const LAS bf16* Kt = dir ? Kbt : Kft;
         bf16x8 af[2][2];
 #pragma unroll
         for (int rb = 0; rb < 2; ++rb)
 #pragma unroll
-            for (int ks = 0; ks < 2; ++ks) af[rb][ks] = *(const LAS bf16x8*)(Vt + (dvb + 16 * rb + fr) * 72 + 32 * ks + 8 * fq);
+            for (int ks = 0; ks < 2; ++ks) af[rb][ks] = *(const LAS bf16x8*)(Kt + (dkb + 16 * rb + fr) * 72 + 32 * ks + 8 * fq);
 #pragma unroll
         for (int cb = 0; cb < 8; ++cb)
 #pragma unroll
-            for (int ks = 0; ks < 2; ++ks) { const bf16x8 bfr = *(const LAS bf16x8*)(Kt + (16 * cb + fr) * 72 + 32 * ks + 8 * fq);
+            for (int ks = 0; ks < 2; ++ks) { const bf16x8 bfr = *(const LAS bf16x8*)(Vt + (16 * cb + fr) * 72 + 32 * ks + 8 * fq);
 #pragma unroll
                 for (int rb = 0; rb < 2; ++rb) acc[rb][cb] = MFMA16(af[rb][ks], bfr, acc[rb][cb]); }
     }
+#undef R1_LOAD
     if (U.ctx) { float* o = out_state + (size_t)((U.b * 2 + dir) * 4 + U.h) * 16384;
 #pragma unroll
         for (int rb = 0; rb < 2; ++rb)
 #pragma unroll
-            for (int cb = 0; cb < 8; ++cb) *(GAS f32x4*)(o + (16 * cb + fr) * 128 + dvb + 16 * rb + 4 * fq) = acc[rb][cb]; }
-    else { float* o = kvws + ((size_t)U.lu * 2 + dir) * 16384;
+            for (int cb = 0; cb < 8; ++cb)
+#pragma unroll
+                for (int r = 0; r < 4; ++r) o[(dkb + 16 * rb + 4 * fq + r) * 128 + 16 * cb + fr] = acc[rb][cb][r]; }
+    else { bf16* o = kvws + ((size_t)U.lu * 2 + dir) * 16384;
 #pragma unroll
         for (int rb = 0; rb < 2; ++rb)
 #pragma unroll
-            for (int cb = 0; cb < 8; ++cb)
-#pragma unroll
-                for (int r = 0; r < 4; ++r) o[(dvb + 16 * rb + 4 * fq + r) * 128 + 16 * cb + fr] = acc[rb][cb][r]; }
+            for (int cb = 0; cb < 8; ++cb) { const unsigned long long pk = (unsigned long long)pk2c(acc[rb][cb][0], acc[rb][cb][1]) | ((unsigned long long)pk2c(acc[rb][cb][2], acc[rb][cb][3]) << 32);
+                *(GAS unsigned long long*)(o + (16 * cb + fr) * 128 + dkb + 16 * rb + 4 * fq) = pk; } }
 }
 
 __device__ __forceinline__ bf16x8 scale8(bf16x8 q, float s) {
-    bf16x8 r;
-#pragma unroll
-    for (int e = 0; e < 8; ++e) r[e] = (short)f2bf(bf2f((unsigned short)q[e]) * s);
-    return r;
-}
-__device__ __forceinline__ void ret_out_unit(LAS unsigned char* lds, int u, int tid, const bf16* proj, const float* ret_decay, const float* kvws, const float* state_ret, bf16* mix) {
+    const v4u u = __builtin_bit_cast(v4u, q); v4u r;
+    r.x = pk2(bflo(u.x) * s, bfhi(u.x) * s); r.y = pk2(bflo(u.y) * s, bfhi(u.y) * s); r.z = pk2(bflo(u.z) * s, bfhi(u.z) * s); r.w = pk2(bflo(u.w) * s, bfhi(u.w) * s);
+    return __builtin_bit_cast(bf16x8, r);
+}
+__device__ __forceinline__ void ret_out_unit(LAS unsigned char* lds, int u, int tid, const bf16* proj, const float* ret_decay, const bf16* kvws, const float* state_ret, bf16* mix) {
     const int lane = tid & 63, w = __builtin_amdgcn_readfirstlane(tid >> 6), fr = lane & 15, fq = lane >> 4;
     const RetUnit U = ret_unit(u);
     const float lgf = log2_sigmoid(ret_decay[U.h]), lgb = log2_sigmoid(ret_decay[4 + U.h]);
@@ -538,31 +617,34 @@
     for (int a = 0; a < 2; ++a)
 #pragma unroll
         for (int c = 0; c < 8; ++c) o[a][c] = (f32x4){0.f, 0.f, 0.f, 0.f};
+    v4u kreg[2], vreg[2];
+#define R2_LOAD(j) do { _Pragma("unroll") for (int i = 0; i < 2; ++i) { const int idx = tid + 512 * i; \
+        kreg[i] = *(const GAS v4u*)(proj + (size_t)(U.row0 + 64 * (j) + (idx >> 4)) * INC + 512 + U.h * 128 + (idx & 15) * 8); \
+        vreg[i] = *(const GAS v4u*)(proj + (size_t)(U.row0 + 64 * (j) + (idx & 63)) * INC + 1024 + U.h * 128 + (idx >> 6) * 8); } } while (0)
+    R2_LOAD(0);
     for (int j = 0; j < 4; ++j) {
         __syncthreads();
 #pragma unroll
         for (int i = 0; i < 2; ++i) { const int idx = tid + 512 * i;
-            { const int r = idx >> 4, ch = idx & 15;
-              *(LAS v4u*)(Ks + r * 136 + ch * 8) = *(const GAS v4u*)(proj + (size_t)(U.row0 + 64 * j + r) * INC + 512 + U.h * 128 + ch * 8); }
-            { const int tt = idx & 63, ch = idx >> 6;
-              const v4u vv = *(const GAS v4u*)(proj + (size_t)(U.row0 + 64 * j + tt) * INC + 1024 + U.h * 128 + ch * 8);
-              const unsigned vw[4] = {vv.x, vv.y, vv.z, vv.w};
+            *(LAS v4u*)(Ks + (idx >> 4) * 136 + (idx & 15) * 8) = kreg[i];
+            { const int tt = idx & 63, ch = idx >> 6; const unsigned vw[4] = {vreg[i].x, vreg[i].y, vreg[i].z, vreg[i].w};
 #pragma unroll
               for (int e = 0; e < 4; ++e) { Vt[(ch * 8 + 2 * e) * 72 + tt] = (bf16)(vw[e] & 0xffffu); Vt[(ch * 8 + 2 * e + 1) * 72 + tt] = (bf16)(vw[e] >> 16); } } }
         __syncthreads();
+        if (j < 3) R2_LOAD(j + 1);
 #pragma unroll
         for (int cb = 0; cb < 4; ++cb) {
             bf16x8 kf[4];
 #pragma unroll
             for (int ks = 0; ks < 4; ++ks) kf[ks] = *(const LAS bf16x8*)(Ks + (16 * cb + fr) * 136 + 32 * ks + 8 * fq);
 #pragma unroll
-            for (int rb = 0; rb < 2; ++rb) { f32x4 s = (f32x4){0.f, 0.f, 0.f, 0.f};
-#pragma unroll
-                for (int ks = 0; ks < 4; ++ks) s = MFMA16(qf[rb][ks], kf[ks], s);
+            for (int rb = 0; rb < 2; ++rb) { f32x4 sc4 = (f32x4){0.f, 0.f, 0.f, 0.f};
+#pragma unroll
+                for (int ks = 0; ks < 4; ++ks) sc4 = MFMA16(qf[rb][ks], kf[ks], sc4);
 #pragma unroll
                 for (int r = 0; r < 4; ++r) { const int d = (32 * w + 16 * rb + 4 * fq + r) - (64 * j + 16 * cb + fr);
-                    const float dec = d > 0 ? exp2f((float)d * lgf) : (d < 0 ? exp2f((float)(-d) * lgb) : 2.f);
-                    Ps[(16 * rb + 4 * fq + r) * 72 + 16 * cb + fr] = (bf16)f2bf(s[r] * dec); } } }
+                    const float dec = d > 0 ? __builtin_amdgcn_exp2f((float)d * lgf) : (d < 0 ? __builtin_amdgcn_exp2f((float)(-d) * lgb) : 2.f);
+                    Ps[(16 * rb + 4 * fq + r) * 72 + 16 * cb + fr] = (bf16)f2bf(sc4[r] * dec); } } }
         LDS_WAIT();
         bf16x8 pf[2][2];
 #pragma unroll
@@ -576,31 +658,33 @@
 #pragma unroll
                 for (int rb = 0; rb < 2; ++rb) o[rb][cb] = MFMA16(pf[rb][ks], vf, o[rb][cb]); }
     }
+#undef R2_LOAD
     if (!U.ctx) {
         for (int dir = 0; dir < 2; ++dir) {
             const float lg = dir ? lgb : lgf;
             float rs[2];
 #pragma unroll
-            for (int rb = 0; rb < 2; ++rb) { const int i = 32 * w + 16 * rb + fr; rs[rb] = exp2f((float)(dir ? (256 - i) : (i + 1)) * lg); }
+            for (int rb = 0; rb < 2; ++rb) { const int i = 32 * w + 16 * rb + fr; rs[rb] = __builtin_amdgcn_exp2f((float)(dir ? (256 - i) : (i + 1)) * lg); }
             for (int s2 = 0; s2 < 2; ++s2) {
                 __syncthreads();
-                { const int dv = tid >> 2, q4 = tid & 3, dk0 = 64 * s2 + 16 * q4;
-                  float a[16];
-#pragma unroll
-                  for (int e = 0; e < 16; ++e) a[e] = 0.f;
+                { const int dv = tid >> 2, q4 = tid & 3;
                   const int lub = U.lu & ~7;
-                  const int lo = dir ? U.sc + 1 : 0, hi = dir ? 8 : U.sc;
-                  for (int s = lo; s < hi; ++s) { const float wgt = exp2f(256.f * (float)(dir ? (s - U.sc - 1) : (U.sc - 1 - s)) * lg);
-                      const float* p = kvws + ((size_t)(lub + s) * 2 + dir) * 16384 + dv * 128 + dk0;
-#pragma unroll
-                      for (int e4 = 0; e4 < 4; ++e4) { const f32x4 t = *(const GAS f32x4*)(p + 4 * e4); a[4 * e4] += wgt * t.x; a[4 * e4 + 1] += wgt * t.y; a[4 * e4 + 2] += wgt * t.z; a[4 * e4 + 3] += wgt * t.w; } }
-                  { const float wgt0 = exp2f(256.f * (float)(dir ? (7 - U.sc) : U.sc) * lg);
-                    const float* s0p = state_ret + (size_t)((U.b * 2 + dir) * 4 + U.h) * 16384 + dv;
-#pragma unroll
-                    for (int e = 0; e < 16; ++e) a[e] += wgt0 * s0p[(dk0 + e) * 128]; }
-                  v4u w0, w1; w0.x = pk2(a[0], a[1]); w0.y = pk2(a[2], a[3]); w0.z = pk2(a[4], a[5]); w0.w = pk2(a[6], a[7]);
-                  w1.x = pk2(a[8], a[9]); w1.y = pk2(a[10], a[11]); w1.z = pk2(a[12], a[13]); w1.w = pk2(a[14], a[15]);
-                  *(LAS v4u*)(Vt + dv * 72 + 16 * q4) = w0; *(LAS v4u*)(Vt + dv * 72 + 16 * q4 + 8) = w1; }
+                  const float wgt0 = __builtin_amdgcn_exp2f(256.f * (float)(dir ? (7 - U.sc) : U.sc) * lg);
+                  const float* s0p = state_ret + (size_t)((U.b * 2 + dir) * 4 + U.h) * 16384 + dv;
+#pragma unroll
+                  for (int hh = 0; hh < 2; ++hh) {
+                      const int dk0 = 64 * s2 + 16 * q4 + 8 * hh;
+                      float a[8];
+#pragma unroll
+                      for (int e = 0; e < 8; ++e) a[e] = wgt0 * s0p[(dk0 + e) * 128];
+#pragma unroll
+                      for (int s = 0; s < 8; ++s) { const bool use = dir ? (s > U.sc) : (s < U.sc);
+                          const float wgt = use ? __builtin_amdgcn_exp2f(256.f * (float)(dir ? (s - U.sc - 1) : (U.sc - 1 - s)) * lg) : 0.f;
+                          const v4u t0 = *(const GAS v4u*)(kvws + ((size_t)(lub + s) * 2 + dir) * 16384 + dv * 128 + dk0);
+                          a[0] += wgt * bflo(t0.x); a[1] += wgt * bfhi(t0.x); a[2] += wgt * bflo(t0.y); a[3] += wgt * bfhi(t0.y);
+                          a[4] += wgt * bflo(t0.z); a[5] += wgt * bfhi(t0.z); a[6] += wgt * bflo(t0.w); a[7] += wgt * bfhi(t0.w); }
+                      v4u w0; w0.x = pk2(a[0], a[1]); w0.y = pk2(a[2], a[3]); w0.z = pk2(a[4], a[5]); w0.w = pk2(a[6], a[7]);
+                      *(LAS v4u*)(Vt + dv * 72 + 16 * q4 + 8 * hh) = w0; } }
                 __syncthreads();
                 bf16x8 qs[2][2];
 #pragma unroll
@@ -614,93 +698,103 @@
             }
         }
     }
+    int lane2 = lane; asm volatile("" : "+v"(lane2));
+    const int fr2 = lane2 & 15, fq2 = lane2 >> 4;
 #pragma unroll
     for (int rb = 0; rb < 2; ++rb)
 #pragma unroll
         for (int r = 0; r < 4; ++r) {
-            float s = 0.f;
-#pragma unroll
-            for (int cb = 0; cb < 8; ++cb) s += o[rb][cb][r];
-            const float mean = sum16(s) * (1.f / 128.f); float q = 0.f;
+            float sm = 0.f;
+#pragma unroll
+            for (int cb = 0; cb < 8; ++cb) sm += o[rb][cb][r];
+            const float mean = sum16(sm) * (1.f / 128.f); float q = 0.f;
 #pragma unroll
             for (int cb = 0; cb < 8; ++cb) { const float d = o[rb][cb][r] - mean; q += d * d; }
             const float rstd = 1.f / sqrtf(sum16(q) * (1.f / 128.f) + LN_EPS);
-            const size_t tok = (size_t)(U.row0 + 32 * w + 16 * rb + 4 * fq + r);
-            const bf16* gp = proj + tok * INC + 1536 + U.h * 128 + fr; bf16* mp = mix + tok * D + U.h * 128 + fr;
+            const size_t tok = (size_t)(U.row0 + 32 * w + 16 * rb + 4 * fq2 + r);
+            const bf16* gp = proj + tok * INC + 1536 + U.h * 128 + fr2; bf16* mp = mix + tok * D + U.h * 128 + fr2;
 #pragma unroll
             for (int cb = 0; cb < 8; ++cb) { const float g = bf2f(gp[16 * cb]); mp[16 * cb] = (bf16)f2bf((o[rb][cb][r] - mean) * rstd * siluf(g)); }
         }
 }
 
-struct S5Ptrs { const bf16* proj; const f32x2* abar; const f32x2* at; const bf16* btab; const bf16* ctab; f32x2* E; const float* s0_re; const float* s0_im; const float* dskip; bf16* yg; float* out_re; float* out_im; };
-__device__ __forceinline__ void s5_task(const bool fin, LAS unsigned char* wl, int task, int lane, const S5Ptrs& P) {
-    constexpr bool FINAL = true;
-    const int crow = task >> 5, g = task & 31, fr = lane & 15, fq = lane >> 4;
-    const bool ctx = crow < 64;
-    const int b = ctx ? (crow >> 2) : ((crow - 64) >> 5), n = ctx ? (crow & 3) : ((crow - 64) & 31), nc = ctx ? 4 : 32, crow0 = crow - n;
-    const int tok0 = crow * 64;
-    LAS float* bu = (LAS float*)wl;
-    LAS bf16* sb = (LAS bf16*)(wl + 8448);
-    f32x4 yacc[4];
-#pragma unroll
-    for (int i = 0; i < 4; ++i) yacc[i] = (f32x4){0.f, 0.f, 0.f, 0.f};
-    bf16x8 cf[4];
-    if (FINAL) {
-#pragma unroll
-        for (int ks = 0; ks < 4; ++ks) cf[ks] = *(const GAS bf16x8*)(P.ctab + (size_t)(g * 16 + fr) * 128 + 32 * ks + 8 * fq);
-    }
-#pragma unroll
-    for (int dir = 0; dir < 2; ++dir) {
-        const int ti = (dir * 32 + g) * 64 + lane;
-        const f32x2 ab = P.abar[ti];
-        float sre = 0.f, sim = 0.f;
-        if (FINAL) {
-            const f32x2 A = P.at[ti];
-            if (fin && !ctx) { const int si = ((b * 2 + dir) * 32 + g) * 64 + lane; sre = P.s0_re[si]; sim = P.s0_im[si]; }
-            const f32x2* ep = P.E + ((size_t)(crow0 * 32 + g) * 2 + dir) * 64 + lane;
-            f32x2 e[32];
-#pragma unroll
-            for (int j = 0; j < 32; ++j) e[j] = (j < nc) ? ep[(size_t)j * 4096] : (f32x2){0.f, 0.f};
-#pragma unroll
-            for (int jj = 0; jj < 32; ++jj) { const int j = dir ? 31 - jj : jj;
-                const bool use = fin && (dir ? (j < nc && j > n) : (j < n));
-                if (use) { const float nr = A.x * sre - A.y * sim + e[j].x, ni = A.x * sim + A.y * sre + e[j].y; sre = nr; sim = ni; } }
+struct S5Ptrs { const bf16* proj; const f32x2* a16; const bf16* tzy; const bf16* we; const float* s0_re; const float* s0_im; bf16* yg; float* out_re; float* out_im; };
+__device__ __forceinline__ void s5_item(LAS unsigned char* lds, int it, int tid, const S5Ptrs& P) {
+    const int lane = tid & 63, w = __builtin_amdgcn_readfirstlane(tid >> 6), fr = lane & 15, fq = lane >> 4;
+    const int g = it / 6, j6 = it - 6 * g;
+    const bool ctx = j6 < 2;
+    const int tokbase = ctx ? j6 * 2048 : NCTX + (j6 - 2) * 2048;
+    LAS unsigned char* UL = lds;
+    LAS unsigned char* EL = lds + 67584;
+    {
+        const bf16* up = P.proj + (size_t)tokbase * INC + 2048 + g * 16;
+        v4u t[8];
+#pragma unroll
+        for (int i = 0; i < 8; ++i) { const int pc = tid + 512 * i, tok = pc >> 1, hf = pc & 1; t[i] = *(const GAS v4u*)(up + (size_t)tok * INC + 8 * hf); }
+#pragma unroll
+        for (int i = 0; i < 8; ++i) { const int pc = tid + 512 * i, tok = pc >> 1, hf = pc & 1; *(LAS v4u*)(UL + (tok >> 4) * 528 + (tok & 15) * 32 + 16 * hf) = t[i]; }
+    }
+    __syncthreads();
+#define S5_LDU(dst, rb) do { _Pragma("unroll") for (int ks = 0; ks < 8; ++ks) dst[ks] = *(const LAS bf16x8*)(UL + (16 * (rb) + fr) * 528 + (2 * ks + (fq >> 1)) * 32 + 16 * (fq & 1)); } while (0)
+    {
+        bf16x8 bE[2][8];
+#pragma unroll
+        for (int nb = 0; nb < 2; ++nb)
+#pragma unroll
+            for (int ks = 0; ks < 8; ++ks) bE[nb][ks] = *(const GAS bf16x8*)(P.we + ((size_t)g * 256 + 16 * (2 * w + nb) + fr) * 256 + 32 * ks + 8 * fq);
+        for (int rb = 0; rb < 8; ++rb) {
+            bf16x8 aU[8]; S5_LDU(aU, rb);
+#pragma unroll
+            for (int nb = 0; nb < 2; ++nb) { f32x4 acc = (f32x4){0.f, 0.f, 0.f, 0.f};
+#pragma unroll
+                for (int ks = 0; ks < 8; ++ks) acc = MFMA16(bE[nb][ks], aU[ks], acc);
+                *(LAS unsigned long long*)(EL + (16 * rb + fr) * 528 + (16 * (2 * w + nb) + 4 * fq) * 2) = (unsigned long long)pk2c(acc[0], acc[1]) | ((unsigned long long)pk2c(acc[2], acc[3]) << 32); }
         }
-        bf16x8 bfg[8];
-#pragma unroll
-        for (int cb = 0; cb < 8; ++cb) bfg[cb] = fq < 2 ? *(const GAS bf16x8*)(P.btab + (size_t)((g * 2 + dir) * 128 + cb * 16 + fr) * 16 + 8 * fq) : zero8();
-#pragma unroll
-        for (int si = 0; si < 4; ++si) {
-            const int sub = dir ? 3 - si : si;
-            const bf16x8 ua = fq < 2 ? *(const GAS bf16x8*)(P.proj + (size_t)(tok0 + 16 * sub + fr) * INC + 2048 + g * 16 + 8 * fq) : zero8();
-#pragma unroll
-            for (int cb = 0; cb < 8; ++cb) { const f32x4 a = MFMA16(ua, bfg[cb], ((f32x4){0.f, 0.f, 0.f, 0.f}));
-#pragma unroll
-                for (int r = 0; r < 4; ++r) bu[(4 * fq + r) * 132 + cb * 16 + fr] = a[r]; }
-            LDS_WAIT();
-            for (int i = 0; i < 16; ++i) { const int t = dir ? 15 - i : i;
-                const float bre = bu[t * 132 + lane], bim = bu[t * 132 + 64 + lane];
-                const float nr = ab.x * sre - ab.y * sim + bre, ni = ab.x * sim + ab.y * sre + bim; sre = nr; sim = ni;
-                if (FINAL) { sb[t * 136 + lane] = (bf16)f2bf(sre); sb[t * 136 + 64 + lane] = (bf16)f2bf(sim); } }
-            if (FINAL) {
-                LDS_WAIT();
-#pragma unroll
-                for (int ks = 0; ks < 4; ++ks) { const bf16x8 sa = *(const LAS bf16x8*)(sb + fr * 136 + 32 * ks + 8 * fq); yacc[sub] = MFMA16(sa, cf[ks], yacc[sub]); }
+    }
+    __syncthreads();
+    {
+        const int nseq = ctx ? 8 : 1, cps = ctx ? 16 : 128;
+        for (int q = w; q < 2 * nseq; q += NWAVES) {
+            const int seq = q >> 1, dir = q & 1;
+            const f32x2 A = P.a16[(dir * 32 + g) * 64 + lane];
+            float sre = 0.f, sim = 0.f;
+            if (!ctx) { const int si = (((j6 - 2) * 2 + dir) * 32 + g) * 64 + lane; sre = P.s0_re[si]; sim = P.s0_im[si]; }
+            LAS bf16* base = (LAS bf16*)(EL + dir * 256) + lane;
+            for (int i0 = 0; i0 < cps; i0 += 8) {
+                float ere[8], eim[8];
+#pragma unroll
+                for (int i = 0; i < 8; ++i) { const int k = seq * cps + (dir ? cps - 1 - (i0 + i) : i0 + i); ere[i] = bf2f(base[k * 264]); eim[i] = bf2f(base[k * 264 + 64]); }
+#pragma unroll
+                for (int i = 0; i < 8; ++i) { const int k = seq * cps + (dir ? cps - 1 - (i0 + i) : i0 + i);
+                    { const unsigned pk = pk2(sre, sim); base[k * 264] = (bf16)(pk & 0xffffu); base[k * 264 + 64] = (bf16)(pk >> 16); }
+                    const float nr = A.x * sre - A.y * sim + ere[i], ni = A.x * sim + A.y * sre + eim[i]; sre = nr; sim = ni; }
             }
-            LDS_WAIT();
+            if (ctx) { const int oi = (((j6 * 8 + seq) * 2 + dir) * 32 + g) * 64 + lane; P.out_re[oi] = sre; P.out_im[oi] = sim; }
         }
-        if (!fin) P.E[((size_t)(crow * 32 + g) * 2 + dir) * 64 + lane] = (f32x2){sre, sim};
-        else if (ctx && (dir ? n == 0 : n == nc - 1)) { const int oi = ((b * 2 + dir) * 32 + g) * 64 + lane; P.out_re[oi] = sre; P.out_im[oi] = sim; }
-    }
-    if (fin) {
-        const float dsk = P.dskip[g * 16 + fr];
-#pragma unroll
-        for (int sub = 0; sub < 4; ++sub)
-#pragma unroll
-            for (int r = 0; r < 4; ++r) { const size_t tok = (size_t)(tok0 + 16 * sub + 4 * fq + r);
-                const float uu = bf2f(P.proj[tok * INC + 2048 + g * 16 + fr]);
-                P.yg[tok * SW + g * 16 + fr] = (bf16)f2bf(gelu_tanh(yacc[sub][r] + dsk * uu)); }
-    }
+    }
+    __syncthreads();
+    {
+        bf16x8 bT[2][16];
+#pragma unroll
+        for (int nb = 0; nb < 2; ++nb)
+#pragma unroll
+            for (int ks = 0; ks < 16; ++ks) bT[nb][ks] = *(const GAS bf16x8*)(P.tzy + ((size_t)g * 256 + 16 * (2 * w + nb) + fr) * 512 + 32 * ks + 8 * fq);
+        for (int rb = 0; rb < 8; ++rb) {
+            bf16x8 aU[8], aS[8]; S5_LDU(aU, rb);
+#pragma unroll
+            for (int ks = 0; ks < 8; ++ks) aS[ks] = *(const LAS bf16x8*)(EL + (16 * rb + fr) * 528 + (32 * ks + 8 * fq) * 2);
+#pragma unroll
+            for (int nb = 0; nb < 2; ++nb) { f32x4 acc = (f32x4){0.f, 0.f, 0.f, 0.f};
+#pragma unroll
+                for (int ks = 0; ks < 8; ++ks) acc = MFMA16(bT[nb][ks], aU[ks], acc);
+#pragma unroll
+                for (int ks = 0; ks < 8; ++ks) acc = MFMA16(bT[nb][8 + ks], aS[ks], acc);
+                const size_t tok = (size_t)(tokbase + (16 * rb + fr) * 16 + 2 * w + nb);
+                const unsigned long long pk = (unsigned long long)pk2(gelu_tanh(acc[0]), gelu_tanh(acc[1])) | ((unsigned long long)pk2(gelu_tanh(acc[2]), gelu_tanh(acc[3])) << 32);
+                *(GAS unsigned long long*)(P.yg + tok * SW + g * 16 + 4 * fq) = pk; }
+        }
+    }
+#undef S5_LDU
 }
 
 struct Args { const float* in[30]; float* out; unsigned char* ws; };
@@ -731,23 +825,19 @@
     float* out_s5im = out_s5re + 16 * 2 * 32 * 64;
 
     float* mod = (float*)(ws + WS_MOD);
-    f32x2* abar = (f32x2*)(ws + WS_ABAR); f32x2* atab = (f32x2*)(ws + WS_AT); bf16* btab = (bf16*)(ws + WS_BTAB); bf16* ctab = (bf16*)(ws + WS_CTAB);
+    f32x2* a16tab = (f32x2*)(ws + WS_AT); bf16* TZY = (bf16*)(ws + WS_TZY); bf16* WE = (bf16*)(ws + WS_WE);
     bf16* WinT = (bf16*)(ws + WS_WIN); bf16* WgluT = (bf16*)(ws + WS_WGLU); bf16* WoutT = (bf16*)(ws + WS_WOUT); bf16* Wff1T = (bf16*)(ws + WS_WFF1); bf16* Wff2T = (bf16*)(ws + WS_WFF2);
-    bf16* H = (bf16*)(ws + WS_H); float* X1 = (float*)(ws + WS_X1); bf16* PROJ = (bf16*)(ws + WS_PROJ); float* KV = (float*)(ws + WS_KV);
-    f32x2* E = (f32x2*)(ws + WS_E); bf16* MIX = (bf16*)(ws + WS_MIX); bf16* YG = (bf16*)(ws + WS_YG); bf16* FFH = (bf16*)(ws + WS_FFH);
-
-    {
-        for (int it = bid; it < 192; it += G) p0_mod_item(lds, it, tid, c_ctx, c_lat, w_ada, b_ada, mod);
-        {
-            const int t0 = bid * 512 + tid, TT = G * 512;
-            for (int i = t0; i < 4096; i += TT) p0_tab_item(i, s5_a_re, s5_a_im, s5_log_dt, s5_b_re, s5_b_im, abar, atab, btab);
-            for (int i = t0; i < 32768; i += TT) { const int gc = i >> 6, p = i & 63; ctab[gc * 128 + p] = (bf16)f2bf(s5_c_re[i]); ctab[gc * 128 + 64 + p] = (bf16)f2bf(-s5_c_im[i]); }
-        }
+    bf16* H = (bf16*)(ws + WS_H); float* X1 = (float*)(ws + WS_X1); bf16* PROJ = (bf16*)(ws + WS_PROJ); bf16* KV = (bf16*)(ws + WS_KV);
+    bf16* MIX = (bf16*)(ws + WS_MIX); bf16* YG = (bf16*)(ws + WS_YG); bf16* FFH = (bf16*)(ws + WS_FFH);
+
+    {
+        if (bid < 192) p0_mod_item(lds, bid, tid, c_ctx, c_lat, w_ada, b_ada, mod);
+        else p0_s5tab_item(lds, (bid - 192) >> 1, (bid - 192) & 1, tid, s5_a_re, s5_a_im, s5_log_dt, s5_b_re, s5_b_im, s5_c_re, s5_c_im, s5_d, a16tab, TZY, WE);
         __syncthreads();
         LAS float* scr = (LAS float*)(lds + wave * 16384);
         constexpr int I_IN = (D / 64) * (INC / 32), I_GLU = (SW / 64) * (SW / 32), I_OUT = (D / 64) * (D / 32), I_F1 = (D / 64) * (FF / 32), I_F2 = (FF / 64) * (D / 32);
         constexpr int NITEMS = I_IN + I_GLU + I_OUT + I_F1 + I_F2;
-        for (int it = gw; it < NITEMS; it += NGW) {
+        if (bid < 192) for (int it = gw; it < NITEMS; it += 192 * NWAVES) {
             int r = it;
             if (r < I_IN) { p0_transpose_item(w_in, D, INC, WinT, scr, r, lane, 512, 1024, KSCALE); continue; } r -= I_IN;
             if (r < I_GLU) { p0_transpose_item(w_glu, SW, SW, WgluT, scr, r, lane, 0, 0, 1.f); continue; } r -= I_GLU;
@@ -772,19 +862,16 @@
     }
     xcd_barrier(bar);
 
-    S5Ptrs SP{PROJ, abar, atab, btab, ctab, E, state_s5_re, state_s5_im, s5_d, YG, out_s5re, out_s5im};
-    for (int u = bid; u < N_RET_UNITS; u += G) ret_states_unit(lds, u, tid, PROJ, ret_decay, KV, out_state);
-    __syncthreads();
-    for (int t = gw; t < N_S5_TASKS; t += NGW) s5_task(false, lds + wave * 12800, t, lane, SP);
+    S5Ptrs SP{PROJ, a16tab, TZY, WE, state_s5_re, state_s5_im, YG, out_s5re, out_s5im};
+    if (bid < N_RET_UNITS) { int tidp = tid; asm volatile("" : "+v"(tidp));
+        ret_states_unit(lds, bid, tidp, PROJ, ret_decay, KV, out_state);
+        __syncthreads();
+        s5_item(lds, bid, tidp, SP); }
     xcd_barrier(bar);
 
-    for (int u = bid; u < N_RET_UNITS; u += G) ret_out_unit(lds, u, tid, PROJ, ret_decay, KV, state_ret, MIX);
-    __syncthreads();
-    for (int t = gw; t < N_S5_TASKS; t += NGW) s5_task(true, lds + wave * 12800, t, lane, SP);
-    xcd_barrier(bar);
-
-    {
-        pg8::Gemm g{YG, WgluT, NTOK, SW, SW}; pg8::StaticOrder S; S.init(NTOK, SW, G, bid);
+    if (bid < N_RET_UNITS) { int tidp = tid; asm volatile("" : "+v"(tidp)); ret_out_unit(lds, bid, tidp, PROJ, ret_decay, KV, state_ret, MIX); }
+    {
+        pg8::Gemm g{YG, WgluT, NTOK, SW, SW}; pg8::StaticOrder S; S.init(NTOK, SW, G - N_RET_UNITS, bid < N_RET_UNITS ? (1 << 20) : bid - N_RET_UNITS);
         pg8::EpiGlu Ep{YG, SW, MIX, D, 512, b_glu};
         pg8::gemm_phase<pg8::EpiGlu, pg8::StaticOrder, PG8_ALIGN, PG8_SP2>(lds, g, S, Ep);
     }
@@ -838,6 +925,7 @@
         if (hipFuncSetAttribute((const void*)fwd_kernel, hipFuncAttributeMaxDynamicSharedMemorySize, LDS_BYTES) != hipSuccess) { fprintf(stderr, "kernel_launch: hipFuncSetAttribute failed\n"); grid = -1; return; }
         if (hipOccupancyMaxActiveBlocksPerMultiprocessor(&per_cu, (const void*)fwd_kernel, NWAVES * 64, LDS_BYTES) != hipSuccess || per_cu < 1) {
             fprintf(stderr, "kernel_launch: occupancy query reports %d workgroups per CU; nothing launched\n", per_cu); (void)hipGetLastError(); grid = -1; return; }
+        if (cus != 256) { fprintf(stderr, "kernel_launch: built for a 256-CU device (got %d); nothing launched\n", cus); grid = -1; return; }
         grid = cus;
     }
     if (grid < 0) return;
```

After: 558.4 us. -12.4%, faster.
